# Kernel tuning notes

Measured on AMD Instinct MI355X. Metric: run time of the kernel, lower is better.

The kernel has to match this reference:

```python
"""One inference step (prompt group + sample group) of a 2-layer hybrid post-norm decoder trunk.

Per layer (DeepNorm post-norm, alpha = (2*DEPTH)**0.25):
  x <- LN_a(alpha*x + 0.5*SwiGLU_a(x))                      (macaron half-step FFN #1)
  x <- LN_m(alpha*x + W_out[ sig(g_A)*PoolBranch + sig(g_B)*GLABranch ])
  x <- LN_b(alpha*x + 0.5*SwiGLU_b(x))                      (macaron half-step FFN #2)
Both token mixers read the same normalised x through ONE combined input projection whose
columns are split into: pool input u | GLA q | GLA k | GLA v | GLA low-rank decay | GLA output
gate r | branch gate A | branch gate B.

Inputs:
  x_prompt  (BATCH, SEQ, D_MODEL)          new sequences, positions 0..SEQ-1
  x_sample  (DEC_BATCH, DEC_SEQ, D_MODEL)  new tokens at positions PAST_LEN..PAST_LEN+DEC_SEQ-1
  state_pool (DEPTH, DEC_BATCH, POOL_BUF, POOL_WIDTH)     last 15 pooling-input rows
  state_gla  (DEPTH, DEC_BATCH, GLA_HEADS, GLA_DK, GLA_DV) GLA recurrent matrix state
  weights (leading DEPTH axis).
Returns the tuple:
  y_prompt        (BATCH, SEQ, D_MODEL)
  y_sample        (DEC_BATCH, DEC_SEQ, D_MODEL)
  new_pool_prompt (DEPTH, BATCH, POOL_BUF, POOL_WIDTH)
  new_gla_prompt  (DEPTH, BATCH, GLA_HEADS, GLA_DK, GLA_DV)
  new_pool_sample (DEPTH, DEC_BATCH, POOL_BUF, POOL_WIDTH)
  new_gla_sample  (DEPTH, DEC_BATCH, GLA_HEADS, GLA_DK, GLA_DV)
"""
import math
import jax, jax.numpy as jnp
from jax import lax
import numpy as np

D_MODEL = 2048
BATCH = 4
SEQ = 2048
DEPTH = 2
DEC_BATCH = 128
DEC_SEQ = 8
PAST_LEN = 16384

POOL_WINDOWS = (2, 4, 8, 16)
POOL_GROUPS = 4
POOL_WIDTH = D_MODEL // 2
POOL_GW = POOL_WIDTH // POOL_GROUPS
POOL_OUT_GW = D_MODEL // POOL_GROUPS
POOL_BUF = max(POOL_WINDOWS) - 1
GLA_HEADS = 4
GLA_DK = D_MODEL // 2 // GLA_HEADS
GLA_DV = D_MODEL // GLA_HEADS
GLA_K = GLA_HEADS * GLA_DK
GLA_V = GLA_HEADS * GLA_DV
GLA_RANK = 16
GLA_TAU = 16.0
GLA_CHUNK = 64
D_FF = 5632
LN_EPS = 1e-5
HEAD_NORM_EPS = 1e-6
ALPHA = (2 * DEPTH) ** 0.25
BETA = (8 * DEPTH) ** -0.25
IN_WIDTH = POOL_WIDTH + 2 * GLA_K + GLA_V + GLA_RANK + GLA_V + 2 * D_MODEL


def _layer_norm(x, g, b):
    xf = x.astype(jnp.float32)
    mu = jnp.mean(xf, axis=-1, keepdims=True)
    xc = xf - mu
    var = jnp.mean(xc * xc, axis=-1, keepdims=True)
    return (xc * lax.rsqrt(var + LN_EPS) * g + b).astype(x.dtype)


def _swiglu(x, w_in, w_out):
    gate, up = jnp.split(x @ w_in, 2, axis=-1)
    return (jax.nn.silu(gate) * up) @ w_out


def _split_proj(h):
    sizes = (POOL_WIDTH, GLA_K, GLA_K, GLA_V, GLA_RANK, GLA_V, D_MODEL, D_MODEL)
    idx = [int(i) for i in np.cumsum(sizes)[:-1]]
    return jnp.split(h, idx, axis=-1)


def _pool_mixer(u, buf, start, pool_w, pool_scale):
    """u (B,T,POOL_WIDTH), buf (B,POOL_BUF,POOL_WIDTH) -> (B,T,D_MODEL), new buf."""
    B, T, P = u.shape
    ext = jnp.concatenate([buf.astype(u.dtype), u], axis=1)
    cs = jnp.cumsum(jnp.concatenate([jnp.zeros((B, 1, P), jnp.float32),
                                     ext.astype(jnp.float32)], axis=1), axis=1)
    off = POOL_BUF + 1
    pos = start + jnp.arange(T)
    outs = []
    for g, w in enumerate(POOL_WINDOWS):
        sl = slice(g * POOL_GW, (g + 1) * POOL_GW)
        win_sum = cs[:, off:off + T, sl] - cs[:, off - w:off - w + T, sl]
        cnt = jnp.minimum(w, pos + 1).astype(jnp.float32)[None, :, None]
        outs.append(win_sum / cnt - u[:, :, sl].astype(jnp.float32))
    pooled = jnp.stack(outs, axis=2).astype(u.dtype)
    y = jnp.einsum('btgc,gcd->btgd', pooled, pool_w).reshape(B, T, D_MODEL) * pool_scale
    return y, ext[:, -POOL_BUF:]


def _gla(q, k, v, loga, S0):
    """Per-token GLA recurrence S_t = diag(a_t) S_{t-1} + k_t^T v_t, o_t = q_t S_t, evaluated in chunks.
    q,k,loga (B,T,H,DK); v (B,T,H,DV); S0 (B,H,DK,DV)."""
    B, T, H, _ = q.shape
    C = math.gcd(T, GLA_CHUNK)
    n = T // C

    def to_chunks(a):
        return a.astype(jnp.float32).reshape(B, n, C, H, a.shape[-1]).transpose(1, 0, 3, 2, 4)

    mask = jnp.tril(jnp.ones((C, C), bool))[None, None, :, :, None]

    def step(S, inp):
        qc, kc, vc, lc = inp
        b = jnp.cumsum(lc, axis=2)
        o_inter = jnp.einsum('bhik,bhkv->bhiv', qc * jnp.exp(b), S)
        diff = b[:, :, :, None, :] - b[:, :, None, :, :]
        decay = jnp.exp(jnp.where(mask, diff, -jnp.inf))
        A = jnp.einsum('bhik,bhjk,bhijk->bhij', qc, kc, decay)
        o = o_inter + jnp.einsum('bhij,bhjv->bhiv', A, vc)
        b_last = b[:, :, -1:, :]
        S_new = jnp.exp(b_last[:, :, 0, :])[..., None] * S + \
            jnp.einsum('bhjk,bhjv->bhkv', kc * jnp.exp(b_last - b), vc)
        return S_new, o

    S_fin, o = lax.scan(step, S0.astype(jnp.float32),
                        (to_chunks(q), to_chunks(k), to_chunks(v), to_chunks(loga)))
    o = o.transpose(1, 0, 3, 2, 4).reshape(B, T, H, v.shape[-1])
    return o, S_fin.astype(S0.dtype)


def _token_mix(x, pool_buf, gla_state, start, w_in, pool_w, pool_scale, a_up, a_bias,
               head_g, w_gla_out, w_out):
    B, T, _ = x.shape
    u, q, k, v, a_lo, r, g_a, g_b = _split_proj(x @ w_in)
    y_a, new_buf = _pool_mixer(u, pool_buf, start, pool_w, pool_scale)
    loga = jax.nn.log_sigmoid((a_lo @ a_up + a_bias).astype(jnp.float32)) / GLA_TAU
    heads = lambda t, d: t.reshape(B, T, GLA_HEADS, d)
    o, new_S = _gla(heads(q, GLA_DK) * GLA_DK ** -0.5, heads(k, GLA_DK), heads(v, GLA_DV),
                    heads(loga, GLA_DK), gla_state)
    o = o * lax.rsqrt(jnp.mean(o * o, axis=-1, keepdims=True) + HEAD_NORM_EPS)
    o = (o.reshape(B, T, GLA_V) * head_g).astype(x.dtype)
    y_b = (o * jax.nn.silu(r)) @ w_gla_out
    merged = jax.nn.sigmoid(g_a) * y_a + jax.nn.sigmoid(g_b) * y_b
    return merged @ w_out, new_buf, new_S


def _trunk(x, pool_bufs, gla_states, start, ln_g, ln_b, w_ffn_in, w_ffn_out, w_in, pool_w,
           pool_scale, a_up, a_bias, head_g, w_gla_out, w_out):
    new_bufs, new_states = [], []
    for l in range(DEPTH):
        x = _layer_norm(ALPHA * x + 0.5 * _swiglu(x, w_ffn_in[l, 0], w_ffn_out[l, 0]),
                        ln_g[l, 0], ln_b[l, 0])
        m, nb, ns = _token_mix(x, pool_bufs[l], gla_states[l], start, w_in[l], pool_w[l],
                               pool_scale[l], a_up[l], a_bias[l], head_g[l], w_gla_out[l], w_out[l])
        x = _layer_norm(ALPHA * x + m, ln_g[l, 1], ln_b[l, 1])
        x = _layer_norm(ALPHA * x + 0.5 * _swiglu(x, w_ffn_in[l, 1], w_ffn_out[l, 1]),
                        ln_g[l, 2], ln_b[l, 2])
        new_bufs.append(nb)
        new_states.append(ns)
    return x, jnp.stack(new_bufs), jnp.stack(new_states)


def setup_inputs(seed: int = 0) -> dict:
    key = jax.random.key(seed)
    ks = jax.random.split(key, 18)
    nrm = lambda k, shape, scale: jax.random.normal(k, shape, jnp.float32) * scale
    return {
        "x_prompt": nrm(ks[0], (BATCH, SEQ, D_MODEL), 1.0),
        "x_sample": nrm(ks[1], (DEC_BATCH, DEC_SEQ, D_MODEL), 1.0),
        "state_pool": nrm(ks[2], (DEPTH, DEC_BATCH, POOL_BUF, POOL_WIDTH), 1.0),
        "state_gla": nrm(ks[3], (DEPTH, DEC_BATCH, GLA_HEADS, GLA_DK, GLA_DV), 0.5),
        "ln_g": 1.0 + nrm(ks[4], (DEPTH, 3, D_MODEL), 0.02),
        "ln_b": nrm(ks[5], (DEPTH, 3, D_MODEL), 0.01),
        "w_ffn_in": nrm(ks[6], (DEPTH, 2, D_MODEL, 2 * D_FF), D_MODEL ** -0.5),
        "w_ffn_out": nrm(ks[7], (DEPTH, 2, D_FF, D_MODEL), BETA * D_FF ** -0.5),
        "w_in": nrm(ks[8], (DEPTH, D_MODEL, IN_WIDTH), D_MODEL ** -0.5),
        "pool_w": nrm(ks[9], (DEPTH, POOL_GROUPS, POOL_GW, POOL_OUT_GW), POOL_GW ** -0.5),
        "pool_scale": 1.0 + nrm(ks[10], (DEPTH, D_MODEL), 0.02),
        "a_up": nrm(ks[11], (DEPTH, GLA_RANK, GLA_K), GLA_RANK ** -0.5),
        "a_bias": nrm(ks[12], (DEPTH, GLA_K), 0.1),
        "head_g": 1.0 + nrm(ks[13], (DEPTH, GLA_V), 0.02),
        "w_gla_out": nrm(ks[14], (DEPTH, GLA_V, D_MODEL), GLA_V ** -0.5),
        "w_out": nrm(ks[15], (DEPTH, D_MODEL, D_MODEL), BETA * D_MODEL ** -0.5),
    }


def reference(x_prompt, x_sample, state_pool, state_gla, ln_g, ln_b, w_ffn_in, w_ffn_out,
              w_in, pool_w, pool_scale, a_up, a_bias, head_g, w_gla_out, w_out):
    B = x_prompt.shape[0]
    zero_pool = jnp.zeros((DEPTH, B, POOL_BUF, POOL_WIDTH), x_prompt.dtype)
    zero_gla = jnp.zeros((DEPTH, B, GLA_HEADS, GLA_DK, GLA_DV), state_gla.dtype)
    y_prompt, new_pool_prompt, new_gla_prompt = _trunk(
        x_prompt, zero_pool, zero_gla, 0, ln_g, ln_b, w_ffn_in, w_ffn_out, w_in, pool_w,
        pool_scale, a_up, a_bias, head_g, w_gla_out, w_out)
    y_sample, new_pool_sample, new_gla_sample = _trunk(
        x_sample, state_pool, state_gla, PAST_LEN, ln_g, ln_b, w_ffn_in, w_ffn_out, w_in, pool_w,
        pool_scale, a_up, a_bias, head_g, w_gla_out, w_out)
    return (y_prompt, y_sample, new_pool_prompt, new_gla_prompt, new_pool_sample, new_gla_sample)
```

## Files before the change

### kernel.hip

```cpp
#include <hip/hip_runtime.h>
#include <cstdio>
#include <cstdint>

#ifndef MK_PER_PHASE
#define MK_PER_PHASE 0
#endif

namespace pg8 {
#define PG8_LAS __attribute__((address_space(3)))
typedef unsigned short bf16_t;
typedef short bf16x8 __attribute__((ext_vector_type(8)));
typedef float f32x4 __attribute__((ext_vector_type(4)));
typedef unsigned u32x4 __attribute__((ext_vector_type(4)));
typedef unsigned u32x2 __attribute__((ext_vector_type(2)));
constexpr int BM = 256, BK = 64, HALF = 128, HTB = HALF * BK * 2  , STAGE_BYTES = 8 * HTB, NXCD = 8, WGM = 8;

__host__ __device__ __forceinline__ int lds_byte(int r, int c) { const int st = (r >> 4) * 2 + (c >> 5), rr = r & 15, cc = c & 31, ob = rr * 64 + cc * 2; return st * 1024 + (ob ^ (((ob >> 9) & 1) << 5)); }
__host__ __device__ __forceinline__ void stage_rc(int b, int& R, int& C) { const int st = b / 1024, sb = b % 1024, swz = sb ^ (((sb >> 9) & 1) << 5); R = (st >> 1) * 16 + swz / 64; C = (st & 1) * 32 + (swz % 64) / 2; }
__host__ __device__ __forceinline__ int perm32(int rho) { const int n = rho >> 4, i = rho & 15; return 8 * (i >> 2) + 4 * n + (i & 3); }

struct Unit { int pm, pn; };
struct Gemm { const bf16_t* A; const bf16_t* Bt; int M, N, K, lda, ldb, a_shift, a_mul; };

struct StaticOrder {
    int nM, nN, nwg, G, c;
    __host__ __device__ void init(int M, int N, int G_, int c_) { nM = M / BM; nN = N / BM; nwg = nM * nN; G = G_; c = c_; }
    __host__ __device__ bool next(int i, Unit& u) const {
        const long L = (long)i * G + c; if (L >= nwg) return false;
        int wgid = (int)L; { const int q = nwg / NXCD, r = nwg % NXCD, xcd = wgid % NXCD, off = wgid / NXCD; wgid = (xcd < r ? xcd * (q + 1) : r * (q + 1) + (xcd - r) * q) + off; }
        const int nig = WGM * nN, gid = wgid / nig, fm = gid * WGM, gsz = (nM - fm) < WGM ? (nM - fm) : WGM;
        u.pm = fm + ((wgid % nig) % gsz); u.pn = (wgid % nig) / gsz; return true;
    }
    __device__ __forceinline__ void a_ready(const Unit&) const {}
    __device__ __forceinline__ void done(const Unit&) const {}
};

__device__ __forceinline__ unsigned cvt_pk_bf16(float lo, float hi) { unsigned r; asm volatile("v_cvt_pk_bf16_f32 %0, %1, %2" : "=v"(r) : "v"(lo), "v"(hi)); return r; }
__device__ __forceinline__ float bf_lo(unsigned w) { return __uint_as_float(w << 16); }
__device__ __forceinline__ float bf_hi(unsigned w) { return __uint_as_float(w & 0xffff0000u); }
__device__ __forceinline__ float sigmoidf_(float x) { return __builtin_amdgcn_rcpf(1.0f + __expf(-x)); }
__device__ __forceinline__ float siluf_(float x) { return x * sigmoidf_(x); }


struct EpiBf16 {
    static constexpr bool PERM = true;
    bf16_t* O; int ldc;
    __device__ __forceinline__ void operator()(const f32x4 (&acc)[2][2][4][2], const Unit& u, int wr, int wc, int fr, int fq) const {
        const int row0 = u.pm * BM + wr * 64 + fr, col0 = u.pn * BM + wc * 32 + 8 * fq;
#pragma unroll
        for (int ai = 0; ai < 2; ++ai)
#pragma unroll
            for (int m = 0; m < 4; ++m) { bf16_t* rowp = O + (size_t)(row0 + ai * HALF + m * 16) * ldc + col0;
#pragma unroll
                for (int bj = 0; bj < 2; ++bj) { const f32x4 v0 = acc[ai][bj][m][0], v1 = acc[ai][bj][m][1];
                    u32x4 w; w.x = cvt_pk_bf16(v0[0], v0[1]); w.y = cvt_pk_bf16(v0[2], v0[3]); w.z = cvt_pk_bf16(v1[0], v1[1]); w.w = cvt_pk_bf16(v1[2], v1[3]);
                    *(u32x4*)(rowp + bj * HALF) = w; } }
    }
};
struct EpiSwiGLU {
    static constexpr bool PERM = true;
    bf16_t* O; int ldc;
    __device__ __forceinline__ void operator()(const f32x4 (&acc)[2][2][4][2], const Unit& u, int wr, int wc, int fr, int fq) const {
        const int row0 = u.pm * BM + wr * 64 + fr, col0 = u.pn * HALF + wc * 32 + 8 * fq;
#pragma unroll
        for (int ai = 0; ai < 2; ++ai)
#pragma unroll
            for (int m = 0; m < 4; ++m) { bf16_t* rowp = O + (size_t)(row0 + ai * HALF + m * 16) * ldc + col0;
                float o[8];
#pragma unroll
                for (int n = 0; n < 2; ++n)
#pragma unroll
                    for (int e = 0; e < 4; ++e) o[4 * n + e] = siluf_(acc[ai][0][m][n][e]) * acc[ai][1][m][n][e];
                u32x4 w; w.x = cvt_pk_bf16(o[0], o[1]); w.y = cvt_pk_bf16(o[2], o[3]); w.z = cvt_pk_bf16(o[4], o[5]); w.w = cvt_pk_bf16(o[6], o[7]);
                *(u32x4*)rowp = w; }
    }
};
struct EpiResid {
    static constexpr bool PERM = false;
    float* Y; const float* resA; const float* resB; int split; float alpha, s;
    __device__ __forceinline__ void operator()(const f32x4 (&acc)[2][2][4][2], const Unit& u, int wr, int wc, int fr, int fq) const {
        const int row0 = u.pm * BM + wr * 64 + fr, col0 = u.pn * BM + wc * 32 + 4 * fq;
        const float* rbase = (u.pm * BM < split) ? resA + (size_t)row0 * 2048 : resB + (size_t)(row0 - split) * 2048;
#pragma unroll
        for (int ai = 0; ai < 2; ++ai)
#pragma unroll
            for (int m = 0; m < 4; ++m) { const size_t ro = (size_t)(ai * HALF + m * 16) * 2048 + col0; float* yp = Y + (size_t)row0 * 2048 + ro; const float* rp = rbase + ro;
#pragma unroll
                for (int bj = 0; bj < 2; ++bj)
#pragma unroll
                    for (int n = 0; n < 2; ++n) { const f32x4 r = *(const f32x4*)(rp + bj * HALF + n * 16); *(f32x4*)(yp + bj * HALF + n * 16) = r * alpha + acc[ai][bj][m][n] * s; }
                asm volatile("" ::: "memory"); }
    }
};
struct EpiUqka {
    static constexpr bool PERM = true;
    bf16_t* HQ; float* ALO;
    __device__ __forceinline__ void operator()(const f32x4 (&acc)[2][2][4][2], const Unit& u, int wr, int wc, int fr, int fq) const {
        const int row0 = u.pm * BM + wr * 64 + fr;
        if (u.pn < 12) {
            const float sc = (u.pn >= 4 && u.pn < 8) ? 0.0625f : 1.0f; const int col0 = u.pn * BM + wc * 32 + 8 * fq;
#pragma unroll
            for (int ai = 0; ai < 2; ++ai)
#pragma unroll
                for (int m = 0; m < 4; ++m) { bf16_t* rowp = HQ + (size_t)(row0 + ai * HALF + m * 16) * 3072 + col0;
#pragma unroll
                    for (int bj = 0; bj < 2; ++bj) { const f32x4 v0 = acc[ai][bj][m][0] * sc, v1 = acc[ai][bj][m][1] * sc;
                        u32x4 w; w.x = cvt_pk_bf16(v0[0], v0[1]); w.y = cvt_pk_bf16(v0[2], v0[3]); w.z = cvt_pk_bf16(v1[0], v1[1]); w.w = cvt_pk_bf16(v1[2], v1[3]);
                        *(u32x4*)(rowp + bj * HALF) = w; } }
        } else if (wc == 0 && fq < 2) {
#pragma unroll
            for (int ai = 0; ai < 2; ++ai)
#pragma unroll
                for (int m = 0; m < 4; ++m) { float* rowp = ALO + (size_t)(row0 + ai * HALF + m * 16) * 16 + 8 * fq;
                    *(f32x4*)rowp = acc[ai][0][m][0]; *(f32x4*)(rowp + 4) = acc[ai][0][m][1]; }
        }
    }
};
struct EpiRgg {
    static constexpr bool PERM = true;
    bf16_t* HR;
    __device__ __forceinline__ void operator()(const f32x4 (&acc)[2][2][4][2], const Unit& u, int wr, int wc, int fr, int fq) const {
        const int row0 = u.pm * BM + wr * 64 + fr, col0 = u.pn * BM + wc * 32 + 8 * fq; const bool is_r = u.pn < 8;
#pragma unroll
        for (int ai = 0; ai < 2; ++ai)
#pragma unroll
            for (int m = 0; m < 4; ++m) { bf16_t* rowp = HR + (size_t)(row0 + ai * HALF + m * 16) * 6144 + col0;
#pragma unroll
                for (int bj = 0; bj < 2; ++bj) { float o[8];
#pragma unroll
                    for (int n = 0; n < 2; ++n)
#pragma unroll
                        for (int e = 0; e < 4; ++e) { const float x = acc[ai][bj][m][n][e], sg = sigmoidf_(x); o[4 * n + e] = is_r ? x * sg : sg; }
                    u32x4 w; w.x = cvt_pk_bf16(o[0], o[1]); w.y = cvt_pk_bf16(o[2], o[3]); w.z = cvt_pk_bf16(o[4], o[5]); w.w = cvt_pk_bf16(o[6], o[7]);
                    *(u32x4*)(rowp + bj * HALF) = w; } }
    }
};
struct EpiPool {
    static constexpr bool PERM = true;
    bf16_t* YA; const bf16_t* HR; const float* ps;
    __device__ __forceinline__ void operator()(const f32x4 (&acc)[2][2][4][2], const Unit& u, int wr, int wc, int fr, int fq) const {
        const int row0 = u.pm * BM + wr * 64 + fr, col0 = u.pn * BM + wc * 32 + 8 * fq;
#pragma unroll
        for (int bj = 0; bj < 2; ++bj) { const f32x4 pv0 = *(const f32x4*)(ps + col0 + bj * HALF), pv1 = *(const f32x4*)(ps + col0 + bj * HALF + 4);
#pragma unroll
        for (int ai = 0; ai < 2; ++ai)
#pragma unroll
            for (int m = 0; m < 4; ++m) { const size_t r = (size_t)(row0 + ai * HALF + m * 16);
                { const u32x4 g = *(const u32x4*)(HR + r * 6144 + 2048 + col0 + bj * HALF);
                    const f32x4 v0 = acc[ai][bj][m][0] * pv0, v1 = acc[ai][bj][m][1] * pv1;
                    u32x4 w; w.x = cvt_pk_bf16(v0[0] * bf_lo(g.x), v0[1] * bf_hi(g.x)); w.y = cvt_pk_bf16(v0[2] * bf_lo(g.y), v0[3] * bf_hi(g.y));
                    w.z = cvt_pk_bf16(v1[0] * bf_lo(g.z), v1[1] * bf_hi(g.z)); w.w = cvt_pk_bf16(v1[2] * bf_lo(g.w), v1[3] * bf_hi(g.w));
                    *(u32x4*)(YA + r * 2048 + col0 + bj * HALF) = w; }
                if (m & 1) asm volatile("" ::: "memory"); } }
    }
};
struct EpiMerge {
    static constexpr bool PERM = true;
    bf16_t* MG; const bf16_t* YA; const bf16_t* HR;
    __device__ __forceinline__ void operator()(const f32x4 (&acc)[2][2][4][2], const Unit& u, int wr, int wc, int fr, int fq) const {
        const int row0 = u.pm * BM + wr * 64 + fr, col0 = u.pn * BM + wc * 32 + 8 * fq;
#pragma unroll
        for (int ai = 0; ai < 2; ++ai)
#pragma unroll
            for (int m = 0; m < 4; ++m) { const size_t r = (size_t)(row0 + ai * HALF + m * 16);
#pragma unroll
                for (int bj = 0; bj < 2; ++bj) { const u32x4 g = *(const u32x4*)(HR + r * 6144 + 4096 + col0 + bj * HALF); const u32x4 y = *(const u32x4*)(YA + r * 2048 + col0 + bj * HALF);
                    const f32x4 v0 = acc[ai][bj][m][0], v1 = acc[ai][bj][m][1];
                    u32x4 w; w.x = cvt_pk_bf16(bf_lo(y.x) + v0[0] * bf_lo(g.x), bf_hi(y.x) + v0[1] * bf_hi(g.x)); w.y = cvt_pk_bf16(bf_lo(y.y) + v0[2] * bf_lo(g.y), bf_hi(y.y) + v0[3] * bf_hi(g.y));
                    w.z = cvt_pk_bf16(bf_lo(y.z) + v1[0] * bf_lo(g.z), bf_hi(y.z) + v1[1] * bf_hi(g.z)); w.w = cvt_pk_bf16(bf_lo(y.w) + v1[2] * bf_lo(g.w), bf_hi(y.w) + v1[3] * bf_hi(g.w));
                    *(u32x4*)(MG + r * 2048 + col0 + bj * HALF) = w; }
                asm volatile("" ::: "memory"); }
    }
};

template <class Epi, class Sched, bool ALIGN_EPI = true, bool SP2 = true>
__device__ __forceinline__ void gemm_phase(PG8_LAS unsigned char* lds, const Gemm g, const Sched& S, const Epi& E) {
    int tid_ = threadIdx.x; asm volatile("" : "+v"(tid_));
    const int tid = tid_, wid = __builtin_amdgcn_readfirstlane(tid >> 6), lane = tid & 63, wr = wid >> 2, wc = wid & 3, fr = lane & 15, fq = lane >> 4;
    const int K = g.K, nt = K / BK;
    unsigned voffA[2], voffB[2];
#pragma unroll
    for (int i = 0; i < 2; ++i) { int R, C; stage_rc(tid * 16 + i * 8192, R, C); const int Rb = Epi::PERM ? ((R & ~31) + perm32(R & 31)) : R;
        voffA[i] = (unsigned)(R * g.lda + C) * 2u; voffB[i] = (unsigned)(Rb * g.ldb + C) * 2u; }
    const size_t kstep = (size_t)(BK * 2);
    const size_t hstepA = (size_t)HALF * g.lda * 2, hstepB = (size_t)HALF * g.ldb * 2;
    const size_t tstepA = 2 * hstepA, tstepB = 2 * hstepB;
    const unsigned ldsw = (unsigned)wid * 1024u;
    const int aoff = lds_byte(wr * 64 + fr, fq * 8), boff = lds_byte(wc * 32 + fr, fq * 8);
#define PG8_SA(b, h) (((b) * 2 + (h)) * HTB)
#define PG8_SB(b, h) ((4 + (b) * 2 + (h)) * HTB)
#define PG8_STAGE(bufoff, gbase, voff) do { _Pragma("unroll") for (int _i = 0; _i < 2; ++_i) \
        __builtin_amdgcn_global_load_lds((const unsigned*)((const char*)(gbase) + (voff)[_i]), (PG8_LAS unsigned*)(lds + (bufoff) + ldsw + _i * 8192), 16, 0, 0); } while (0)
#define PG8_LDA(dst, b, h) do { _Pragma("unroll") for (int m = 0; m < 4; ++m) _Pragma("unroll") for (int k = 0; k < 2; ++k) dst[m][k] = *(const PG8_LAS bf16x8*)(lds + PG8_SA(b, h) + aoff + m * 2048 + k * 1024); } while (0)
#define PG8_LDB(dst, b, h) do { _Pragma("unroll") for (int n = 0; n < 2; ++n) _Pragma("unroll") for (int k = 0; k < 2; ++k) dst[n][k] = *(const PG8_LAS bf16x8*)(lds + PG8_SB(b, h) + boff + n * 2048 + k * 1024); } while (0)
#define PG8_MMA(ai, bj, At, Bt) do { __builtin_amdgcn_s_setprio(1); _Pragma("unroll") for (int m = 0; m < 4; ++m) _Pragma("unroll") for (int n = 0; n < 2; ++n) _Pragma("unroll") for (int k = 0; k < 2; ++k) \
        acc[ai][bj][m][n] = __builtin_amdgcn_mfma_f32_16x16x32_bf16(Bt[n][k], At[m][k], acc[ai][bj][m][n], 0, 0, 0); __builtin_amdgcn_s_setprio(0); } while (0)
#define PG8_WAIT_V(n) asm volatile("s_waitcnt vmcnt(" #n ")" ::: "memory")
#define PG8_WAIT_L(n) asm volatile("s_waitcnt lgkmcnt(" #n ")" ::: "memory")
#define PG8_BAR __builtin_amdgcn_s_barrier()
#define PG8_SCHED __builtin_amdgcn_sched_barrier(0)
#define PG8_APTR(u) ((const char*)g.A + (size_t)(u).pm * tstepA + (size_t)(((u).pn >> g.a_shift) * g.a_mul) * 2)
#define PG8_BPTR(u) ((const char*)g.Bt + (size_t)(u).pn * tstepB)
    Unit cur, nxt; int ui = 0;
    if (!S.next(0, cur)) return;
    f32x4 acc[2][2][4][2];
#pragma unroll
    for (int a = 0; a < 2; ++a)
#pragma unroll
        for (int b = 0; b < 2; ++b)
#pragma unroll
            for (int m = 0; m < 4; ++m)
#pragma unroll
                for (int n = 0; n < 2; ++n) acc[a][b][m][n] = (f32x4){0.f, 0.f, 0.f, 0.f};
    bf16x8 At[4][2], B0[2][2], B1[2][2];
    const char* cA = PG8_APTR(cur); const char* cB = PG8_BPTR(cur);
    S.a_ready(cur);
    if constexpr (SP2) {
        PG8_STAGE(PG8_SB(0, 0), cB, voffB); PG8_STAGE(PG8_SB(0, 1), cB + hstepB, voffB); PG8_STAGE(PG8_SA(0, 0), cA, voffA); PG8_STAGE(PG8_SA(0, 1), cA + hstepA, voffA);
        if (wr == 1) PG8_BAR;
        PG8_WAIT_V(2); PG8_BAR;
        PG8_STAGE(PG8_SB(1, 0), cB + kstep, voffB); PG8_STAGE(PG8_SA(1, 0), cA + kstep, voffA); PG8_STAGE(PG8_SB(1, 1), cB + hstepB + kstep, voffB);
        PG8_WAIT_V(6); PG8_BAR;
    } else {
        PG8_STAGE(PG8_SB(0, 0), cB, voffB); PG8_STAGE(PG8_SA(0, 0), cA, voffA); PG8_STAGE(PG8_SB(0, 1), cB + hstepB, voffB); PG8_STAGE(PG8_SA(0, 1), cA + hstepA, voffA);
        if (wr == 1) PG8_BAR;
        PG8_WAIT_V(4); PG8_BAR;
        PG8_STAGE(PG8_SB(1, 0), cB + kstep, voffB); PG8_STAGE(PG8_SA(1, 0), cA + kstep, voffA); PG8_STAGE(PG8_SB(1, 1), cB + hstepB + kstep, voffB);
        PG8_WAIT_V(6); PG8_BAR;
    }
    for (;;) {
        const bool has_next = S.next(ui + 1, nxt);
        const char* nA = has_next ? PG8_APTR(nxt) : cA; const char* nB = has_next ? PG8_BPTR(nxt) : cB;
        for (int t = 0; t < nt; t += 2) {
            const bool last = (t == nt - 2);
            const char* a1 = cA + (size_t)(t + 1) * kstep;
            const char* a2 = last ? nA : cA + (size_t)(t + 2) * kstep; const char* b2 = last ? nB : cB + (size_t)(t + 2) * kstep;
            const char* a3 = a2 + kstep; const char* b3 = b2 + kstep;
            if (last && has_next) S.a_ready(nxt);
            if constexpr (SP2) {
            PG8_LDB(B0, 0, 0); PG8_LDB(B1, 0, 1); PG8_SCHED; PG8_LDA(At, 0, 0); PG8_STAGE(PG8_SA(1, 1), a1 + hstepA, voffA);
            PG8_WAIT_V(8); PG8_WAIT_L(0); PG8_BAR; PG8_MMA(0, 0, At, B0); PG8_MMA(0, 1, At, B1); PG8_BAR; PG8_SCHED;
            PG8_LDA(At, 0, 1); PG8_STAGE(PG8_SB(0, 0), b2, voffB); PG8_STAGE(PG8_SB(0, 1), b2 + hstepB, voffB); PG8_STAGE(PG8_SA(0, 0), a2, voffA);
            PG8_WAIT_V(8); PG8_WAIT_L(0); PG8_BAR; PG8_MMA(1, 0, At, B0); PG8_MMA(1, 1, At, B1); PG8_BAR; PG8_SCHED;
            PG8_LDB(B0, 1, 0); PG8_LDB(B1, 1, 1); PG8_SCHED; PG8_LDA(At, 1, 0); PG8_STAGE(PG8_SA(0, 1), a2 + hstepA, voffA);
            PG8_WAIT_V(8); PG8_WAIT_L(0); PG8_BAR; PG8_MMA(0, 0, At, B0); PG8_MMA(0, 1, At, B1); PG8_BAR; PG8_SCHED;
            PG8_LDA(At, 1, 1); PG8_STAGE(PG8_SB(1, 0), b3, voffB); PG8_STAGE(PG8_SB(1, 1), b3 + hstepB, voffB); PG8_STAGE(PG8_SA(1, 0), a3, voffA);
            PG8_WAIT_V(8); PG8_WAIT_L(0); PG8_BAR; PG8_MMA(1, 0, At, B0); PG8_MMA(1, 1, At, B1); PG8_BAR; PG8_SCHED;
            } else {
            PG8_LDB(B0, 0, 0); PG8_SCHED; PG8_LDA(At, 0, 0); PG8_STAGE(PG8_SA(1, 1), a1 + hstepA, voffA);
            PG8_WAIT_L(8); PG8_BAR; PG8_WAIT_L(0); PG8_MMA(0, 0, At, B0); PG8_BAR; PG8_SCHED;
            PG8_LDB(B1, 0, 1); PG8_STAGE(PG8_SB(0, 0), b2, voffB);
            PG8_BAR; PG8_WAIT_L(0); PG8_MMA(0, 1, At, B1); PG8_BAR;
            PG8_LDA(At, 0, 1); PG8_STAGE(PG8_SA(0, 0), a2, voffA);
            PG8_BAR; PG8_WAIT_L(0); PG8_MMA(1, 0, At, B0); PG8_BAR; PG8_SCHED;
            PG8_STAGE(PG8_SB(0, 1), b2 + hstepB, voffB);
            PG8_WAIT_V(6); PG8_BAR; PG8_MMA(1, 1, At, B1); PG8_BAR;
            PG8_LDB(B0, 1, 0); PG8_SCHED; PG8_LDA(At, 1, 0); PG8_STAGE(PG8_SA(0, 1), a2 + hstepA, voffA);
            PG8_WAIT_L(8); PG8_BAR; PG8_WAIT_L(0); PG8_MMA(0, 0, At, B0); PG8_BAR; PG8_SCHED;
            PG8_LDB(B1, 1, 1); PG8_STAGE(PG8_SB(1, 0), b3, voffB);
            PG8_BAR; PG8_WAIT_L(0); PG8_MMA(0, 1, At, B1); PG8_BAR;
            PG8_LDA(At, 1, 1); PG8_STAGE(PG8_SA(1, 0), a3, voffA);
            PG8_BAR; PG8_WAIT_L(0); PG8_MMA(1, 0, At, B0); PG8_BAR; PG8_SCHED;
            PG8_STAGE(PG8_SB(1, 1), b3 + hstepB, voffB);
            PG8_WAIT_V(6); PG8_BAR; PG8_MMA(1, 1, At, B1); PG8_BAR;
            }
        }
        if constexpr (ALIGN_EPI) { if (wr == 0) PG8_BAR; }
        E(acc, cur, wr, wc, fr, fq); S.done(cur);
        if (!has_next) break;
#pragma unroll
        for (int a = 0; a < 2; ++a)
#pragma unroll
            for (int b = 0; b < 2; ++b)
#pragma unroll
                for (int m = 0; m < 4; ++m)
#pragma unroll
                    for (int n = 0; n < 2; ++n) acc[a][b][m][n] = (f32x4){0.f, 0.f, 0.f, 0.f};
        cur = nxt; cA = nA; cB = nB; ++ui;
        if constexpr (ALIGN_EPI) { if (wr == 1) PG8_BAR; }
    }
    PG8_WAIT_V(0);
    if constexpr (!ALIGN_EPI) { if (wr == 0) PG8_BAR; }
    PG8_BAR;
#undef PG8_SA
#undef PG8_SB
#undef PG8_STAGE
#undef PG8_LDA
#undef PG8_LDB
#undef PG8_MMA
#undef PG8_WAIT_V
#undef PG8_WAIT_L
#undef PG8_BAR
#undef PG8_SCHED
#undef PG8_APTR
#undef PG8_BPTR
}
}

constexpr int NWAVES = 8;
constexpr int D = 2048, MP = 8192, MS = 1024, M = MP + MS;
constexpr int SEQ = 2048, NB = 4, DECB = 128, DECT = 8;
constexpr int FF = 5632, FF2 = 2 * FF, INW = 11280;
constexpr int PW = 1024, PBUF = 15;
constexpr int GH = 4, DK = 256, DV = 512, GK = 1024, GV = 2048, RANK = 16;
constexpr float LN_EPS = 1e-5f, HN_EPS = 1e-6f;
constexpr float ALPHA = 1.41421356237309515f;
constexpr int NCHUNK = 256;

constexpr size_t O_Y = 0, O_NPP = (size_t)M * D, O_NGP = O_NPP + (size_t)2 * NB * PBUF * PW, O_NPS = O_NGP + (size_t)2 * NB * GH * DK * DV,
                 O_NGS = O_NPS + (size_t)2 * DECB * PBUF * PW, O_END = O_NGS + (size_t)2 * DECB * GH * DK * DV;

constexpr size_t MiB = 1u << 20;
constexpr size_t WS_CTL = 0, CTL_ZERO_BYTES = 1 * MiB;
constexpr size_t SZ_WFI = (size_t)FF2 * D * 2, SZ_WFO = (size_t)D * FF * 2, SZ_WUQKA = (size_t)3328 * D * 2, SZ_WV = (size_t)D * D * 2, SZ_WRGG = (size_t)6144 * D * 2,
                 SZ_WPOOL = (size_t)2048 * 256 * 2, SZ_WSQ = (size_t)D * D * 2;
constexpr size_t WS_WFI = 1 * MiB;
constexpr size_t WS_WFO = WS_WFI + 4 * SZ_WFI;
constexpr size_t WS_WUQKA = WS_WFO + 4 * SZ_WFO;
constexpr size_t WS_WV = WS_WUQKA + 2 * SZ_WUQKA;
constexpr size_t WS_WRGG = WS_WV + 2 * SZ_WV;
constexpr size_t WS_WPOOL = WS_WRGG + 2 * SZ_WRGG;
constexpr size_t WS_WGO = WS_WPOOL + 2 * SZ_WPOOL;
constexpr size_t WS_WO = WS_WGO + 2 * SZ_WSQ;
constexpr size_t WS_XF = WS_WO + 2 * SZ_WSQ;
constexpr size_t WS_XB = WS_XF + (size_t)M * D * 4;
constexpr size_t WS_Y = WS_XB + (size_t)M * D * 2;
constexpr size_t WS_ACT = WS_Y + (size_t)M * D * 4;
constexpr size_t WS_HQ = WS_ACT + (size_t)M * FF * 2;
constexpr size_t WS_HR = WS_HQ + (size_t)M * 3072 * 2;
constexpr size_t WS_VT = WS_HR + (size_t)M * 6144 * 2;
constexpr size_t WS_ALO = WS_VT + (size_t)M * D * 2;
constexpr size_t WS_POOLED = WS_ALO + 1 * MiB;
constexpr size_t WS_QT = WS_POOLED + (size_t)M * 1024 * 2;
constexpr size_t WS_KT = WS_QT + (size_t)M * 1024 * 2;
constexpr size_t WS_KHT = WS_KT + (size_t)M * 1024 * 2;
constexpr size_t WS_GDEC = WS_KHT + (size_t)M * 1024 * 2;
constexpr size_t WS_ORAW = WS_GDEC + 1 * MiB;
constexpr size_t WS_OG = WS_ORAW + (size_t)M * D * 4;
constexpr size_t WS_YA = WS_OG + (size_t)M * D * 2;
constexpr size_t WS_MG = WS_YA + (size_t)M * D * 2;
constexpr size_t WS_END = WS_MG + (size_t)M * D * 2;
constexpr int CW_BAR = 4096;
constexpr int CW_QUEUE = 16384;

constexpr int RING_BYTES = 135168;
constexpr int LDSCTL_OFF = RING_BYTES, MISC_OFF = LDSCTL_OFF + 320;
constexpr int LDS_BYTES = 147456;

#define GAS __attribute__((address_space(1)))
#define LAS __attribute__((address_space(3)))
typedef unsigned short bf16;
typedef unsigned v4u __attribute__((ext_vector_type(4)));
typedef unsigned v2u __attribute__((ext_vector_type(2)));
typedef float f32x4 __attribute__((ext_vector_type(4)));
typedef float f32x2 __attribute__((ext_vector_type(2)));
typedef short bf16x8 __attribute__((ext_vector_type(8)));
typedef short bf16x4 __attribute__((ext_vector_type(4)));
typedef GAS unsigned gu32;
#define RLX_AGENT __ATOMIC_RELAXED, __HIP_MEMORY_SCOPE_AGENT
#define LDS_WAIT() asm volatile("s_waitcnt lgkmcnt(0)" ::: "memory")
#define VM_WAIT() asm volatile("s_waitcnt vmcnt(0)" ::: "memory")
__device__ __forceinline__ unsigned f2bf(float f) { unsigned u = __builtin_bit_cast(unsigned, f); return (u + 0x7fffu + ((u >> 16) & 1u)) >> 16; }
__device__ __forceinline__ unsigned pk2(float lo, float hi) { return pg8::cvt_pk_bf16(lo, hi); }
__device__ __forceinline__ float bf2f(bf16 b) { return __uint_as_float(((unsigned)b) << 16); }

#define XB_TMO      128
#define XB_XCNT(j)  (256  + 64 * (j))
#define XB_XSUB(j)  (1280 + 64 * (j))
#define XB_XGEN(j)  (2304 + 64 * (j))
#define XB_TOP      3328
#define XB_TOPGEN   3392
#define XCD_BAR_WORDS 3456
#define XB_SPIN_CAP (1u << 20)

__device__ __forceinline__ unsigned xb_ld(unsigned* p)              { return __hip_atomic_load(p, __ATOMIC_RELAXED, __HIP_MEMORY_SCOPE_AGENT); }
__device__ __forceinline__ unsigned xb_add(unsigned* p, unsigned v) { return __hip_atomic_fetch_add(p, v, __ATOMIC_RELAXED, __HIP_MEMORY_SCOPE_AGENT); }
__device__ __forceinline__ unsigned xb_xcc_id() { return (unsigned)__builtin_amdgcn_s_getreg((3 << 11) | 20) & 0xFu; }
#define XB_SPIN(cond, bar) do { unsigned _sp = 0; while (cond) { __builtin_amdgcn_s_sleep(1); \
    if ((++_sp & 255u) == 0u) { if (xb_ld(&(bar)[XB_TMO])) break; if (_sp > XB_SPIN_CAP) { atomicAdd(&(bar)[XB_TMO], 1u); break; } } } } while (0)

struct XcdBarrier { unsigned* bar; unsigned x; volatile LAS unsigned* st; };

__device__ __forceinline__ XcdBarrier xcd_barrier_post(unsigned* bar, volatile LAS unsigned* st) {
    XcdBarrier b; b.bar = bar; b.x = xb_xcc_id(); b.st = st;
    if (threadIdx.x == 0) (void)xb_add(&bar[XB_XCNT(b.x)], 1u);
    return b;
}
__device__ __forceinline__ void xcd_barrier_complete(unsigned* bar, unsigned x, unsigned& nloc, unsigned& nx) {
    const unsigned G = gridDim.x * gridDim.y * gridDim.z;
    unsigned sum, cnt, mine, sp = 0u;
    for (;;) {
        sum = 0u; cnt = 0u; mine = 0u;
#pragma unroll
        for (unsigned j = 0; j < 16; ++j) { const unsigned c = xb_ld(&bar[XB_XCNT(j)]); sum += c; cnt += (c > 0u) ? 1u : 0u; mine = (j == x) ? c : mine; }
        if (sum == G) break;
        __builtin_amdgcn_s_sleep(1);
        if ((++sp & 255u) == 0u) { if (xb_ld(&bar[XB_TMO])) break; if (sp > XB_SPIN_CAP) { atomicAdd(&bar[XB_TMO], 1u); break; } }
    }
    nloc = mine > 0u ? mine : 1u; nx = cnt > 0u ? cnt : 1u;
}
__device__ __forceinline__ void xcd_barrier(const XcdBarrier& b) {
    asm volatile("s_waitcnt vmcnt(0)" ::: "memory");
    __syncthreads();
    if (threadIdx.x == 0) {
        unsigned* bar = b.bar;
        __builtin_amdgcn_s_waitcnt(0);
        unsigned nloc = b.st[0], nx = b.st[1];
        if (nloc == 0u) { xcd_barrier_complete(bar, b.x, nloc, nx); b.st[0] = nloc; b.st[1] = nx; }
        const unsigned old = xb_add(&bar[XB_XSUB(b.x)], 1u);
        const unsigned gen = old / nloc;
        if (old + 1u == (gen + 1u) * nloc) {
            __builtin_amdgcn_fence(__ATOMIC_RELEASE, "agent");
            asm volatile("s_waitcnt vmcnt(0)" ::: "memory");
            const unsigned og = xb_add(&bar[XB_TOP], 1u);
            const unsigned tg = og / nx;
            if (og + 1u == (tg + 1u) * nx) xb_add(&bar[XB_TOPGEN], 1u);
            else XB_SPIN(xb_ld(&bar[XB_TOPGEN]) == tg, bar);
            __builtin_amdgcn_fence(__ATOMIC_ACQUIRE, "agent");
            xb_add(&bar[XB_XGEN(b.x)], 1u);
            asm volatile("s_waitcnt vmcnt(0)" ::: "memory");
        } else {
            XB_SPIN(xb_ld(&bar[XB_XGEN(b.x)]) == gen, bar);
            __builtin_amdgcn_fence(__ATOMIC_ACQUIRE, "agent");
            asm volatile("s_waitcnt vmcnt(0)" ::: "memory");
        }
    }
    __syncthreads();
}

struct Args { const float* in[16]; float* out; unsigned char* ws; int ph_lo, ph_hi; };
extern __shared__ __attribute__((aligned(16))) unsigned char lds_raw[];
constexpr int TAB_OFF = LDSCTL_OFF + 64;
#define LDSB ((LAS unsigned char*)lds_raw)
__device__ __forceinline__ GAS unsigned char* tab_ptr(int i) {
    volatile LAS unsigned* t = (volatile LAS unsigned*)(LDSB + TAB_OFF) + 2 * i;
    const unsigned lo = __builtin_amdgcn_readfirstlane(t[0]), hi = __builtin_amdgcn_readfirstlane(t[1]);
    return (GAS unsigned char*)(((unsigned long long)hi << 32) | lo);
}
#define TP(T, i) ((T*)tab_ptr(i))
#define TID ((int)threadIdx.x)
#define LANE ((int)(threadIdx.x & 63))
#define WAVE (__builtin_amdgcn_readfirstlane((int)(threadIdx.x >> 6)))
#define GRID ((int)gridDim.x)
#define BID ((int)blockIdx.x)
struct Frame {};
__device__ __forceinline__ int opaque_tid() { int t = threadIdx.x; asm volatile("" : "+v"(t)); return t; }
#define PHASE_IDS const int tid_o = opaque_tid(), lane_o = tid_o & 63, wave_o = __builtin_amdgcn_readfirstlane(tid_o >> 6)
__device__ __forceinline__ float wave_sum(float v) {
#pragma unroll
    for (int o = 1; o < 64; o <<= 1) v += __shfl_xor(v, o);
    return v;
}

__device__ __forceinline__ void transpose_item(const float* W, int ldw, int k0, int n0, bf16* WT, int ldd, int dst_row0, LAS float* scr, int lane) {
#pragma unroll 8
    for (int i = 0; i < 32; ++i) { const int kk = 2 * i + (lane >> 5); scr[kk * 33 + (lane & 31)] = W[(size_t)(k0 + kk) * ldw + n0 + (lane & 31)]; }
    LDS_WAIT(); asm volatile("" ::: "memory");
    const int c = lane & 7;
#pragma unroll
    for (int j = 0; j < 4; ++j) { const int n = (lane >> 3) + 8 * j; const LAS float* s = scr + (8 * c) * 33 + n;
        v4u o; o.x = pk2(s[0 * 33], s[1 * 33]); o.y = pk2(s[2 * 33], s[3 * 33]); o.z = pk2(s[4 * 33], s[5 * 33]); o.w = pk2(s[6 * 33], s[7 * 33]);
        *(GAS v4u*)(WT + (size_t)(dst_row0 + n) * ldd + k0 + 8 * c) = o; }
    LDS_WAIT(); asm volatile("" ::: "memory");
}
constexpr int IT_FI = (D / 64) * (FF2 / 32);
constexpr int IT_FO = (FF / 64) * (D / 32);
constexpr int IT_UQK = (D / 64) * (3072 / 32);
constexpr int IT_ALO = (D / 64);
constexpr int IT_V = (D / 64) * (2048 / 32);
constexpr int IT_RGG = (D / 64) * (6144 / 32);
constexpr int IT_POOL = 4 * (256 / 64) * (512 / 32);
constexpr int IT_SQ = (D / 64) * (D / 32);
constexpr int IT_LAYER = 2 * IT_FI + 2 * IT_FO + IT_UQK + IT_ALO + IT_V + IT_RGG + IT_POOL + 2 * IT_SQ;

__device__ __forceinline__ void p0_prologue(Frame& F) {
    PHASE_IDS;
    unsigned char* const ws = TP(unsigned char, 17);
    LAS float* scr = (LAS float*)(LDSB + wave_o * 16384);
    const int gw = BID * NWAVES + wave_o, NGW = GRID * NWAVES;
    const float* w_ffn_in = TP(const float, 6); const float* w_ffn_out = TP(const float, 7); const float* w_in = TP(const float, 8); const float* pool_w = TP(const float, 9);
    const float* w_gla_out = TP(const float, 14); const float* w_out = TP(const float, 15);
    for (int it = gw; it < 2 * IT_LAYER; it += NGW) {
        const int l = it / IT_LAYER; int r = it % IT_LAYER;
        if (r < 2 * IT_FI) { const int f = r / IT_FI; r %= IT_FI; const int nblk = FF2 / 32, kb = r / nblk, nb = r % nblk, n0 = 32 * nb, seg = n0 / FF, c = n0 % FF;
            transpose_item(w_ffn_in + (size_t)(l * 2 + f) * D * FF2, FF2, 64 * kb, n0, (bf16*)(ws + WS_WFI + (size_t)(l * 2 + f) * SZ_WFI), D, 256 * (c / 128) + 128 * seg + (c % 128), scr, lane_o); continue; }
        r -= 2 * IT_FI;
        if (r < 2 * IT_FO) { const int f = r / IT_FO; r %= IT_FO; const int nblk = D / 32, kb = r / nblk, nb = r % nblk;
            transpose_item(w_ffn_out + (size_t)(l * 2 + f) * FF * D, D, 64 * kb, 32 * nb, (bf16*)(ws + WS_WFO + (size_t)(l * 2 + f) * SZ_WFO), FF, 32 * nb, scr, lane_o); continue; }
        r -= 2 * IT_FO;
        const float* wi = w_in + (size_t)l * D * INW;
        if (r < IT_UQK) { const int nblk = 3072 / 32, kb = r / nblk, nb = r % nblk;
            transpose_item(wi, INW, 64 * kb, 32 * nb, (bf16*)(ws + WS_WUQKA + (size_t)l * SZ_WUQKA), D, 32 * nb, scr, lane_o); continue; }
        r -= IT_UQK;
        if (r < IT_ALO) { transpose_item(wi, INW, 64 * r, 5120, (bf16*)(ws + WS_WUQKA + (size_t)l * SZ_WUQKA), D, 3072, scr, lane_o); continue; }
        r -= IT_ALO;
        if (r < IT_V) { const int nblk = 2048 / 32, kb = r / nblk, nb = r % nblk;
            transpose_item(wi, INW, 64 * kb, 3072 + 32 * nb, (bf16*)(ws + WS_WV + (size_t)l * SZ_WV), D, 32 * nb, scr, lane_o); continue; }
        r -= IT_V;
        if (r < IT_RGG) { const int nblk = 6144 / 32, kb = r / nblk, nb = r % nblk;
            transpose_item(wi, INW, 64 * kb, 5136 + 32 * nb, (bf16*)(ws + WS_WRGG + (size_t)l * SZ_WRGG), D, 32 * nb, scr, lane_o); continue; }
        r -= IT_RGG;
        if (r < IT_POOL) { const int g = r / 64, rr = r % 64, kb = rr / 16, nb = rr % 16;
            transpose_item(pool_w + (size_t)(l * 4 + g) * 256 * 512, 512, 64 * kb, 32 * nb, (bf16*)(ws + WS_WPOOL + (size_t)l * SZ_WPOOL), 256, g * 512 + 32 * nb, scr, lane_o); continue; }
        r -= IT_POOL;
        if (r < IT_SQ) { const int nblk = D / 32, kb = r / nblk, nb = r % nblk;
            transpose_item(w_gla_out + (size_t)l * D * D, D, 64 * kb, 32 * nb, (bf16*)(ws + WS_WGO + (size_t)l * SZ_WSQ), D, 32 * nb, scr, lane_o); continue; }
        r -= IT_SQ;
        { const int nblk = D / 32, kb = r / nblk, nb = r % nblk;
            transpose_item(w_out + (size_t)l * D * D, D, 64 * kb, 32 * nb, (bf16*)(ws + WS_WO + (size_t)l * SZ_WSQ), D, 32 * nb, scr, lane_o); }
    }
    for (int l = 0; l < 2; ++l) { GAS v4u* z = (GAS v4u*)(ws + WS_WUQKA + (size_t)l * SZ_WUQKA + (size_t)3104 * D * 2); const int n16 = (3328 - 3104) * D * 2 / 16;
        for (int i = gw * 64 + lane_o; i < n16; i += NGW * 64) z[i] = (v4u){0u, 0u, 0u, 0u}; }
    const float* xp = TP(const float, 0); const float* xs = TP(const float, 1); bf16* XB = (bf16*)(ws + WS_XB);
    for (int m = gw; m < M; m += NGW) { const float* src = m < MP ? xp + (size_t)m * D : xs + (size_t)(m - MP) * D;
        const GAS f32x4* xr = (const GAS f32x4*)src + lane_o; GAS v2u* o8 = (GAS v2u*)(XB + (size_t)m * D) + lane_o;
#pragma unroll
        for (int j = 0; j < 8; ++j) { const f32x4 v = xr[64 * j]; o8[64 * j] = (v2u){pk2(v.x, v.y), pk2(v.z, v.w)}; } }
}

__device__ __forceinline__ void ln_phase(Frame& F, const float* Y, const float* g, const float* b, float* outF, bf16* outB) {
    PHASE_IDS;
    const int gw = BID * NWAVES + wave_o, NGW = GRID * NWAVES;
    for (int m = gw; m < M; m += NGW) {
        const GAS f32x4* xr = (const GAS f32x4*)(Y + (size_t)m * D) + lane_o;
        f32x4 v[8]; float s = 0.f;
#pragma unroll
        for (int j = 0; j < 8; ++j) { v[j] = xr[64 * j]; s += (v[j].x + v[j].y) + (v[j].z + v[j].w); }
        const float mean = wave_sum(s) * (1.f / D); float s2 = 0.f;
#pragma unroll
        for (int j = 0; j < 8; ++j) { v[j] = v[j] - mean; s2 += (v[j].x * v[j].x + v[j].y * v[j].y) + (v[j].z * v[j].z + v[j].w * v[j].w); }
        const float rstd = 1.f / sqrtf(wave_sum(s2) * (1.f / D) + LN_EPS);
        GAS f32x4* of = (GAS f32x4*)(outF + (size_t)m * D) + lane_o;
#pragma unroll
        for (int j = 0; j < 8; ++j) { const f32x4 gg = *((const f32x4*)g + lane_o + 64 * j), bb = *((const f32x4*)b + lane_o + 64 * j);
            v[j] = v[j] * rstd * gg + bb; of[64 * j] = v[j]; }
        if (outB) { GAS v2u* o8 = (GAS v2u*)(outB + (size_t)m * D) + lane_o;
#pragma unroll
            for (int j = 0; j < 8; ++j) o8[64 * j] = (v2u){pk2(v[j].x, v[j].y), pk2(v[j].z, v[j].w)}; }
    }
}

__device__ __forceinline__ void prepass_phase(Frame& F, int l) {
    PHASE_IDS;
    unsigned char* const ws = TP(unsigned char, 17); float* const outp = TP(float, 16);
    LAS float* tile = (LAS float*)(LDSB + wave_o * 16640);
    const int gw = BID * NWAVES + wave_o, NGW = GRID * NWAVES, lane = lane_o;
    const bf16* HQ = (const bf16*)(ws + WS_HQ); const float* ALO = (const float*)(ws + WS_ALO);
    bf16* QT = (bf16*)(ws + WS_QT); bf16* KT = (bf16*)(ws + WS_KT); bf16* KHT = (bf16*)(ws + WS_KHT); bf16* PO = (bf16*)(ws + WS_POOLED); float* GD = (float*)(ws + WS_GDEC);
    const float* state_pool = TP(const float, 2) + (size_t)l * DECB * PBUF * PW; const float* a_up = TP(const float, 11) + (size_t)l * RANK * GK; const float* a_bias = TP(const float, 12) + (size_t)l * GK;
    float* NPP = outp + O_NPP + (size_t)l * NB * PBUF * PW; float* NPS = outp + O_NPS + (size_t)l * DECB * PBUF * PW;
    for (int it = gw; it < 4096; it += NGW) {
        const bool samp = it >= 2048; const int r = it & 2047, cb = r & 15, cid = r >> 4;
        const int b = samp ? cid : (cid >> 5), ci = samp ? 0 : (cid & 31);
        const int t0 = samp ? MP + 8 * b : b * SEQ + 64 * ci, ntok = samp ? 8 : 64, pos0 = samp ? 0 : 64 * ci;
        const int c = 64 * cb + lane;
        float aup[16];
#pragma unroll
        for (int j = 0; j < 16; ++j) aup[j] = a_up[j * GK + c];
        const float ab = a_bias[c];
        float alo[16];
        { const int tr = lane < ntok ? lane : ntok - 1; const GAS f32x4* ap = (const GAS f32x4*)(ALO + (size_t)(t0 + tr) * 16);
#pragma unroll
          for (int j = 0; j < 4; ++j) { const f32x4 v = ap[j]; alo[4 * j] = v.x; alo[4 * j + 1] = v.y; alo[4 * j + 2] = v.z; alo[4 * j + 3] = v.w; } }
        const int w = 2 << (c >> 8);
        float wsum = 0.f;
        for (int j = 1; j < w; ++j) { const int p = pos0 - j;
            float e;
            if (p >= 0) e = bf2f(HQ[(size_t)(t0 - j) * 3072 + c]);
            else e = samp ? state_pool[((size_t)b * PBUF + (PBUF + p)) * PW + c] : 0.f;
            wsum += e; }
        if (samp) { for (int j = 0; j < 7; ++j) NPS[((size_t)b * PBUF + j) * PW + c] = state_pool[((size_t)b * PBUF + 8 + j) * PW + c]; }
        float bs = 0.f;
#pragma unroll 1
        for (int tb = 0; tb < ntok; tb += 8) {
            float uu[8], qq[8], kk[8], uo[8];
#pragma unroll
            for (int j = 0; j < 8; ++j) { const size_t row = (size_t)(t0 + tb + j);
                uu[j] = bf2f(HQ[row * 3072 + c]); qq[j] = bf2f(HQ[row * 3072 + 1024 + c]); kk[j] = bf2f(HQ[row * 3072 + 2048 + c]);
                const int p = pos0 + tb + j - w + 1;
                if (p >= 0) uo[j] = bf2f(HQ[(size_t)(t0 + tb + j - w + 1) * 3072 + c]);
                else uo[j] = samp ? state_pool[((size_t)b * PBUF + (PBUF + p)) * PW + c] : 0.f; }
#pragma unroll
            for (int j = 0; j < 8; ++j) { const int t = tb + j;
                float z = ab;
#pragma unroll
                for (int r = 0; r < 16; ++r) z += __uint_as_float(__builtin_amdgcn_readlane(__float_as_uint(alo[r]), t)) * aup[r];
                const float la = -(fmaxf(-z, 0.f) + log1pf(__expf(-fabsf(z)))) * 0.0625f;
                bs += la;
                const size_t row = (size_t)(t0 + t);
                const float uq = uu[j], qv = qq[j], kv = kk[j];
                const float eb = __expf(bs), enb = __expf(-bs);
                QT[row * 1024 + c] = (bf16)f2bf(qv * eb);
                const float kt = kv * enb;
                KT[row * 1024 + c] = (bf16)f2bf(kt);
                tile[lane * 65 + t] = kt;
                wsum += uq;
                const int pos = pos0 + t; const float cnt = samp ? (float)w : (float)(pos + 1 < w ? pos + 1 : w);
                PO[row * 1024 + c] = (bf16)f2bf(wsum / cnt - uq);
                wsum -= uo[j];
                if (samp) NPS[((size_t)b * PBUF + 7 + t) * PW + c] = uq;
                else if (ci == 31 && t >= 49) NPP[((size_t)b * PBUF + (t - 49)) * PW + c] = uq;
            }
        }
        const float gl = __expf(bs);
        GD[(size_t)((samp ? 128 : 0) + cid) * 1024 + c] = gl;
        LDS_WAIT(); asm volatile("" ::: "memory");
        const int tg = lane & 7;
#pragma unroll
        for (int i = 0; i < 8; ++i) { const int ch = 8 * i + (lane >> 3); const float gch = __shfl(gl, ch);
            if (8 * tg < ntok) { const LAS float* s = tile + ch * 65 + 8 * tg;
                v4u o; o.x = pk2(s[0] * gch, s[1] * gch); o.y = pk2(s[2] * gch, s[3] * gch); o.z = pk2(s[4] * gch, s[5] * gch); o.w = pk2(s[6] * gch, s[7] * gch);
                *(GAS v4u*)(KHT + (size_t)(64 * cb + ch) * M + t0 + 8 * tg) = o; } }
        LDS_WAIT(); asm volatile("" ::: "memory");
    }
}

#define BAR_LDS() do { asm volatile("s_waitcnt lgkmcnt(0)" ::: "memory"); __builtin_amdgcn_s_barrier(); asm volatile("" ::: "memory"); } while (0)
constexpr int GL_QS = 0, GL_ROW = 528, GL_KT = GL_QS + 64 * GL_ROW, GL_KH = GL_KT + 64 * GL_ROW, GL_KH_STRIDE = 144, GL_AL = GL_KH + 256 * GL_KH_STRIDE, GL_AL_STRIDE = 144,
              GL_G = GL_AL + 64 * GL_AL_STRIDE, GL_END = GL_G + 1024;
static_assert(GL_END <= RING_BYTES, "GLA LDS");
__device__ __forceinline__ void gla_prompt_unit(Frame& F, int l, int u) {
    PHASE_IDS;
    unsigned char* const ws = TP(unsigned char, 17);
    const int b = u >> 4, h = (u >> 2) & 3, vq = u & 3, w = wave_o, lane = lane_o, l15 = lane & 15, q = lane >> 4, tid = tid_o;
    const bf16* QT = (const bf16*)(ws + WS_QT); const bf16* KT = (const bf16*)(ws + WS_KT); const bf16* KHT = (const bf16*)(ws + WS_KHT); const bf16* VT = (const bf16*)(ws + WS_VT);
    const float* GD = (const float*)(ws + WS_GDEC); float* ORAW = (float*)(ws + WS_ORAW);
    const int vcol0 = h * 512 + vq * 128 + 16 * w;
    LAS unsigned char* lds = LDSB;
    f32x4 S[16];
#pragma unroll
    for (int i = 0; i < 16; ++i) S[i] = (f32x4){0.f, 0.f, 0.f, 0.f};
    v4u rq[4], rk[4], rh[4]; f32x4 rg = (f32x4){0.f, 0.f, 0.f, 0.f}; bf16x8 vfn[2];
#define GLP_LOAD(CI) do { const int t0n = b * SEQ + 64 * (CI); \
        _Pragma("unroll") for (int i = 0; i < 4; ++i) { const int p = tid + 512 * i, row = p >> 5, cs = p & 31; \
            rq[i] = *(const GAS v4u*)(QT + (size_t)(t0n + row) * 1024 + h * 256 + cs * 8); rk[i] = *(const GAS v4u*)(KT + (size_t)(t0n + row) * 1024 + h * 256 + cs * 8); } \
        _Pragma("unroll") for (int i = 0; i < 4; ++i) { const int p = tid + 512 * i, row = p >> 3, cs = p & 7; \
            rh[i] = *(const GAS v4u*)(KHT + (size_t)(h * 256 + row) * M + t0n + cs * 8); } \
        if (tid < 64) rg = *(const GAS f32x4*)(GD + (size_t)(b * 32 + (CI)) * 1024 + h * 256 + 4 * tid); \
        _Pragma("unroll") for (int s = 0; s < 2; ++s) vfn[s] = *(const GAS bf16x8*)(VT + (size_t)(vcol0 + l15) * M + t0n + 32 * s + 8 * q); } while (0)
    GLP_LOAD(0);
#pragma unroll 1
    for (int ci = 0; ci < 32; ++ci) {
        const int t0 = b * SEQ + 64 * ci;
        BAR_LDS();
#pragma unroll
        for (int i = 0; i < 4; ++i) { const int p = tid + 512 * i, row = p >> 5, cs = p & 31;
            *(LAS v4u*)(lds + GL_QS + row * GL_ROW + cs * 16) = rq[i]; *(LAS v4u*)(lds + GL_KT + row * GL_ROW + cs * 16) = rk[i]; }
#pragma unroll
        for (int i = 0; i < 4; ++i) { const int p = tid + 512 * i, row = p >> 3, cs = p & 7; *(LAS v4u*)(lds + GL_KH + row * GL_KH_STRIDE + cs * 16) = rh[i]; }
        if (tid < 64) *(LAS f32x4*)(lds + GL_G + 16 * tid) = rg;
        bf16x8 vf[2]; vf[0] = vfn[0]; vf[1] = vfn[1];
        if (ci + 1 < 32) GLP_LOAD(ci + 1);
        BAR_LDS();
        {
            const int it = w >> 1;
#pragma unroll
            for (int jj = 0; jj < 2; ++jj) { const int jt = 2 * (w & 1) + jj;
                f32x4 acc = (f32x4){0.f, 0.f, 0.f, 0.f};
                if (jt <= it) {
#pragma unroll
                    for (int sh = 0; sh < 2; ++sh) {
                        bf16x8 af[4], bfr[4];
#pragma unroll
                        for (int s = 0; s < 4; ++s) { af[s] = *(const LAS bf16x8*)(lds + GL_QS + (16 * it + l15) * GL_ROW + (32 * (4 * sh + s) + 8 * q) * 2);
                            bfr[s] = *(const LAS bf16x8*)(lds + GL_KT + (16 * jt + l15) * GL_ROW + (32 * (4 * sh + s) + 8 * q) * 2); }
                        __builtin_amdgcn_sched_barrier(0);
#pragma unroll
                        for (int s = 0; s < 4; ++s) acc = __builtin_amdgcn_mfma_f32_16x16x32_bf16(af[s], bfr[s], acc, 0, 0, 0);
                        __builtin_amdgcn_sched_barrier(0);
                    }
                }
#pragma unroll
                for (int r = 0; r < 4; ++r) { const int i = 16 * it + 4 * q + r, j = 16 * jt + l15; const float v = (j <= i) ? acc[r] : 0.f;
                    *(LAS bf16*)(lds + GL_AL + i * GL_AL_STRIDE + j * 2) = (bf16)f2bf(v); }
            }
        }
        BAR_LDS();
        f32x4 oT[4];
#pragma unroll
        for (int it = 0; it < 4; ++it) oT[it] = (f32x4){0.f, 0.f, 0.f, 0.f};
        {
            v2u qlo[2][4], qhi[2][4];
#define GLP_QF(buf, s) do { _Pragma("unroll") for (int it = 0; it < 4; ++it) { const LAS unsigned char* qp = lds + GL_QS + (16 * it + l15) * GL_ROW + (32 * (s) + 4 * q) * 2; \
                qlo[buf][it] = *(const LAS v2u*)qp; qhi[buf][it] = *(const LAS v2u*)(qp + 32); } } while (0)
            GLP_QF(0, 0);
#pragma unroll
            for (int s = 0; s < 8; ++s) {
                if (s + 1 < 8) GLP_QF((s + 1) & 1, s + 1);
                __builtin_amdgcn_sched_barrier(0);
                bf16x8 sf; { const f32x4 x0 = S[2 * s], x1 = S[2 * s + 1]; v4u wv; wv.x = pk2(x0[0], x0[1]); wv.y = pk2(x0[2], x0[3]); wv.z = pk2(x1[0], x1[1]); wv.w = pk2(x1[2], x1[3]); sf = __builtin_bit_cast(bf16x8, wv); }
#pragma unroll
                for (int it = 0; it < 4; ++it) {
                    const bf16x8 qf = __builtin_bit_cast(bf16x8, (v4u){qlo[s & 1][it].x, qlo[s & 1][it].y, qhi[s & 1][it].x, qhi[s & 1][it].y});
                    oT[it] = __builtin_amdgcn_mfma_f32_16x16x32_bf16(sf, qf, oT[it], 0, 0, 0);
                }
                __builtin_amdgcn_sched_barrier(0);
            }
#undef GLP_QF
        }
        {
            bf16x8 af[2][4];
#pragma unroll
            for (int s = 0; s < 2; ++s)
#pragma unroll
                for (int it = 0; it < 4; ++it) af[s][it] = *(const LAS bf16x8*)(lds + GL_AL + (16 * it + l15) * GL_AL_STRIDE + (32 * s + 8 * q) * 2);
            __builtin_amdgcn_sched_barrier(0);
#pragma unroll
            for (int s = 0; s < 2; ++s)
#pragma unroll
                for (int it = 0; it < 4; ++it) oT[it] = __builtin_amdgcn_mfma_f32_16x16x32_bf16(vf[s], af[s][it], oT[it], 0, 0, 0);
        }
#pragma unroll
        for (int it = 0; it < 4; ++it) *(GAS f32x4*)(ORAW + (size_t)(t0 + 16 * it + l15) * 2048 + vcol0 + 4 * q) = oT[it];
        {
            bf16x8 kf[2][2][2]; f32x4 gv[2][2];
#define GLP_KF(buf, kg) do { _Pragma("unroll") for (int kk = 0; kk < 2; ++kk) { const int kt = 2 * (kg) + kk; gv[buf][kk] = *(const LAS f32x4*)(lds + GL_G + (16 * kt + 4 * q) * 4); \
                _Pragma("unroll") for (int s = 0; s < 2; ++s) kf[buf][kk][s] = *(const LAS bf16x8*)(lds + GL_KH + (16 * kt + l15) * GL_KH_STRIDE + (32 * s + 8 * q) * 2); } } while (0)
            GLP_KF(0, 0);
#pragma unroll
            for (int kg = 0; kg < 8; ++kg) {
                if (kg + 1 < 8) GLP_KF((kg + 1) & 1, kg + 1);
                __builtin_amdgcn_sched_barrier(0);
#pragma unroll
                for (int kk = 0; kk < 2; ++kk) { const int kt = 2 * kg + kk;
                    f32x4 acc = S[kt] * gv[kg & 1][kk];
#pragma unroll
                    for (int s = 0; s < 2; ++s) acc = __builtin_amdgcn_mfma_f32_16x16x32_bf16(kf[kg & 1][kk][s], vf[s], acc, 0, 0, 0);
                    S[kt] = acc; }
                __builtin_amdgcn_sched_barrier(0);
            }
#undef GLP_KF
        }
    }
#undef GLP_LOAD
    float* NG = TP(float, 16) + O_NGP + ((size_t)((l * NB + b) * GH + h) * DK) * DV;
#pragma unroll
    for (int kt = 0; kt < 16; ++kt)
#pragma unroll
        for (int r = 0; r < 4; ++r) NG[(size_t)(16 * kt + 4 * q + r) * DV + vq * 128 + 16 * w + l15] = S[kt][r];
    BAR_LDS();
}

constexpr int GS_REC = 0, GS_REC_STRIDE = 20  , GS_A = 256 * GS_REC_STRIDE * 4, GS_KT = GS_A + 64 * 4, GS_RED = GS_KT + 8 * 257 * 4, GS_END = GS_RED + 4 * 8 * 512 * 4;
static_assert(GS_END <= RING_BYTES, "GLA sample LDS");
__device__ __forceinline__ void gla_sample_unit(Frame& F, int l, int u) {
    PHASE_IDS;
    unsigned char* const ws = TP(unsigned char, 17);
    const int b = u >> 2, h = u & 3, tid = tid_o;
    const bf16* QT = (const bf16*)(ws + WS_QT); const bf16* KT = (const bf16*)(ws + WS_KT); const bf16* KHT = (const bf16*)(ws + WS_KHT); const bf16* VT = (const bf16*)(ws + WS_VT);
    const float* GD = (const float*)(ws + WS_GDEC); float* ORAW = (float*)(ws + WS_ORAW);
    const float* S0 = TP(const float, 3) + ((size_t)((l * DECB + b) * GH + h) * DK) * DV; float* S1 = TP(float, 16) + O_NGS + ((size_t)((l * DECB + b) * GH + h) * DK) * DV;
    LAS float* rec = (LAS float*)(LDSB + GS_REC);
    LAS float* Am = (LAS float*)(LDSB + GS_A);
    LAS float* kts = (LAS float*)(LDSB + GS_KT);
    LAS float* red = (LAS float*)(LDSB + GS_RED);
    const int row0 = MP + 8 * b;
    const int c4 = tid & 127, kq = tid >> 7;
    const GAS f32x4* sp = (const GAS f32x4*)(S0 + (size_t)(64 * kq) * DV) + c4; GAS f32x4* dp = (GAS f32x4*)(S1 + (size_t)(64 * kq) * DV) + c4;
    f32x4 cur[8], nxt[8];
#pragma unroll
    for (int j = 0; j < 8; ++j) cur[j] = __builtin_nontemporal_load(sp + (size_t)j * (DV / 4));
    __syncthreads();
    { const int i = tid >> 6, k4 = (tid & 63) * 4;
      const v2u qw = *(const GAS v2u*)(QT + (size_t)(row0 + i) * 1024 + h * 256 + k4); const v2u kw = *(const GAS v2u*)(KT + (size_t)(row0 + i) * 1024 + h * 256 + k4);
      rec[(k4 + 0) * GS_REC_STRIDE + i] = pg8::bf_lo(qw.x); rec[(k4 + 1) * GS_REC_STRIDE + i] = pg8::bf_hi(qw.x); rec[(k4 + 2) * GS_REC_STRIDE + i] = pg8::bf_lo(qw.y); rec[(k4 + 3) * GS_REC_STRIDE + i] = pg8::bf_hi(qw.y);
      kts[i * 257 + k4 + 0] = pg8::bf_lo(kw.x); kts[i * 257 + k4 + 1] = pg8::bf_hi(kw.x); kts[i * 257 + k4 + 2] = pg8::bf_lo(kw.y); kts[i * 257 + k4 + 3] = pg8::bf_hi(kw.y); }
    if (tid < 256) { const int k = tid; const v4u kh = *(const GAS v4u*)(KHT + (size_t)(h * 256 + k) * M + row0);
      LAS float* rp = rec + k * GS_REC_STRIDE + 8;
      rp[0] = pg8::bf_lo(kh.x); rp[1] = pg8::bf_hi(kh.x); rp[2] = pg8::bf_lo(kh.y); rp[3] = pg8::bf_hi(kh.y); rp[4] = pg8::bf_lo(kh.z); rp[5] = pg8::bf_hi(kh.z); rp[6] = pg8::bf_lo(kh.w); rp[7] = pg8::bf_hi(kh.w);
      rp[8] = GD[(size_t)(128 + b) * 1024 + h * 256 + k]; }
    float vv[8][4];
#pragma unroll
    for (int e = 0; e < 4; ++e) { const v4u t = *(const GAS v4u*)(VT + (size_t)(h * 512 + 4 * c4 + e) * M + row0);
        vv[0][e] = pg8::bf_lo(t.x); vv[1][e] = pg8::bf_hi(t.x); vv[2][e] = pg8::bf_lo(t.y); vv[3][e] = pg8::bf_hi(t.y); vv[4][e] = pg8::bf_lo(t.z); vv[5][e] = pg8::bf_hi(t.z); vv[6][e] = pg8::bf_lo(t.w); vv[7][e] = pg8::bf_hi(t.w); }
    __syncthreads();
    if (tid < 64) { const int i = tid >> 3, j = tid & 7; float s = 0.f;
      if (j <= i) for (int k = 0; k < 256; ++k) s += rec[k * GS_REC_STRIDE + i] * kts[j * 257 + k];
      Am[tid] = s; }
    f32x4 o[8];
#pragma unroll
    for (int i = 0; i < 8; ++i) o[i] = (f32x4){0.f, 0.f, 0.f, 0.f};
#pragma unroll 1
    for (int kb = 0; kb < 8; ++kb) {
        if (kb + 1 < 8) {
#pragma unroll
            for (int j = 0; j < 8; ++j) nxt[j] = __builtin_nontemporal_load(sp + (size_t)(8 * (kb + 1) + j) * (DV / 4));
        }
#pragma unroll
        for (int j = 0; j < 8; ++j) {
            const int kk = 8 * kb + j; const f32x4 s0 = cur[j];
            const LAS f32x4* rp = (const LAS f32x4*)(rec + (64 * kq + kk) * GS_REC_STRIDE);
            const f32x4 q0 = rp[0], q1 = rp[1], k0 = rp[2], k1 = rp[3]; const float g = rec[(64 * kq + kk) * GS_REC_STRIDE + 16];
            f32x4 sn = s0 * g;
#pragma unroll
            for (int jj = 0; jj < 4; ++jj) { const f32x4 v = (f32x4){vv[jj][0], vv[jj][1], vv[jj][2], vv[jj][3]}; sn += v * k0[jj]; }
#pragma unroll
            for (int jj = 0; jj < 4; ++jj) { const f32x4 v = (f32x4){vv[4 + jj][0], vv[4 + jj][1], vv[4 + jj][2], vv[4 + jj][3]}; sn += v * k1[jj]; }
#pragma unroll
            for (int i = 0; i < 4; ++i) { o[i] += s0 * q0[i]; o[4 + i] += s0 * q1[i]; }
            __builtin_nontemporal_store(sn, dp + (size_t)kk * (DV / 4));
        }
#pragma unroll
        for (int j = 0; j < 8; ++j) cur[j] = nxt[j];
    }
#pragma unroll
    for (int i = 0; i < 8; ++i) *(LAS f32x4*)(red + ((kq * 8 + i) * 512 + 4 * c4)) = o[i];
    __syncthreads();
#pragma unroll
    for (int rr = 0; rr < 2; ++rr) { const int idx = tid + 512 * rr, i = idx >> 7, cg = idx & 127;
        f32x4 acc = *(const LAS f32x4*)(red + ((0 * 8 + i) * 512 + 4 * cg)) + *(const LAS f32x4*)(red + ((1 * 8 + i) * 512 + 4 * cg)) + *(const LAS f32x4*)(red + ((2 * 8 + i) * 512 + 4 * cg)) + *(const LAS f32x4*)(red + ((3 * 8 + i) * 512 + 4 * cg));
#pragma unroll
        for (int j = 0; j < 8; ++j) { const float aij = (j <= i) ? Am[i * 8 + j] : 0.f; acc += (f32x4){vv[j][0], vv[j][1], vv[j][2], vv[j][3]} * aij; }
        *(GAS f32x4*)(ORAW + (size_t)(row0 + i) * 2048 + h * 512 + 4 * cg) = acc; }
}

__device__ __forceinline__ void postnorm_phase(Frame& F, int l) {
    PHASE_IDS;
    unsigned char* const ws = TP(unsigned char, 17);
    const int gw = BID * NWAVES + wave_o, NGW = GRID * NWAVES, lane = lane_o;
    const float* ORAW = (const float*)(ws + WS_ORAW); const bf16* HR = (const bf16*)(ws + WS_HR); bf16* OG = (bf16*)(ws + WS_OG); const float* hg = TP(const float, 13) + (size_t)l * GV;
    for (int m = gw; m < M; m += NGW) {
        const GAS f32x4* orow = (const GAS f32x4*)(ORAW + (size_t)m * 2048);
        f32x4 v[8]; float rs[4];
#pragma unroll
        for (int hh = 0; hh < 4; ++hh) { v[2 * hh] = orow[hh * 128 + lane]; v[2 * hh + 1] = orow[hh * 128 + 64 + lane];
            float s = 0.f;
#pragma unroll
            for (int e = 0; e < 4; ++e) s += v[2 * hh][e] * v[2 * hh][e] + v[2 * hh + 1][e] * v[2 * hh + 1][e];
            rs[hh] = 1.f / sqrtf(wave_sum(s) * (1.f / 512.f) + HN_EPS); }
#pragma unroll
        for (int j = 0; j < 8; ++j) { const int col = (j >> 1) * 512 + (j & 1) * 256 + 4 * lane;
            const f32x4 g4 = *(const f32x4*)(hg + col); const v2u rw = *(const GAS v2u*)(HR + (size_t)m * 6144 + col);
            const f32x4 x = v[j] * rs[j >> 1] * g4;
            *(GAS v2u*)(OG + (size_t)m * 2048 + col) = (v2u){pk2(x[0] * pg8::bf_lo(rw.x), x[1] * pg8::bf_hi(rw.x)), pk2(x[2] * pg8::bf_lo(rw.y), x[3] * pg8::bf_hi(rw.y))}; }
    }
}

constexpr int N_PHASES = 27;
#ifndef REP_P0
#define REP_P0 1
#endif
#ifndef REP_FFI
#define REP_FFI 1
#endif
#ifndef REP_FFO
#define REP_FFO 1
#endif
#ifndef REP_LN
#define REP_LN 1
#endif
#ifndef REP_MIXIN
#define REP_MIXIN 1
#endif
#ifndef REP_PRE
#define REP_PRE 1
#endif
#ifndef REP_GLA
#define REP_GLA 1
#endif
#ifndef REP_POST
#define REP_POST 1
#endif
#ifndef REP_GLAP
#define REP_GLAP 1
#endif
#ifndef REP_GLAS
#define REP_GLAS 1
#endif
#ifndef REP_GO
#define REP_GO 1
#endif
#ifndef REP_WO
#define REP_WO 1
#endif
#define WSP(T, off) ((T*)(TP(unsigned char, 17) + (off)))
__global__ void __launch_bounds__(NWAVES * 64, 2) mega_fwd(Args args) {
    Frame F;
    for (int u = TID; u < (LDS_BYTES - LDSCTL_OFF) / 4; u += NWAVES * 64) ((LAS unsigned*)(LDSB + LDSCTL_OFF))[u] = 0u;
    __syncthreads();
    if (TID == 0) {
        LAS unsigned long long* tab = (LAS unsigned long long*)(LDSB + TAB_OFF);
#pragma unroll
        for (int i = 0; i < 16; ++i) tab[i] = (unsigned long long)args.in[i];
        tab[16] = (unsigned long long)args.out; tab[17] = (unsigned long long)args.ws;
    }
    const int lo = args.ph_lo, hi = args.ph_hi;
    __syncthreads();
    if (hi - lo > 1) (void)xcd_barrier_post(WSP(unsigned, WS_CTL) + CW_BAR, (volatile LAS unsigned*)(LDSB + MISC_OFF) + 8);
#define IN(k) (lo <= (k) && (k) < hi)
#define GRIDBAR() do { XcdBarrier bar_; bar_.bar = WSP(unsigned, WS_CTL) + CW_BAR; bar_.x = xb_xcc_id(); bar_.st = (volatile LAS unsigned*)(LDSB + MISC_OFF) + 8; xcd_barrier(bar_); } while (0)
#define REPEAT(n) _Pragma("unroll 1") for (int rep_ = 0; rep_ < (n); ++rep_)
#define REPBAR() do { if (rep_) GRIDBAR(); } while (0)
#define SEAM(k) do { if (IN(k) && IN((k) + 1)) { XcdBarrier bar_; bar_.bar = WSP(unsigned, WS_CTL) + CW_BAR; bar_.x = xb_xcc_id(); bar_.st = (volatile LAS unsigned*)(LDSB + MISC_OFF) + 8; xcd_barrier(bar_); } } while (0)
    int ph = 0;
#ifndef SKIP_P0
    if (IN(ph)) REPEAT(REP_P0) { REPBAR(); p0_prologue(F); }
#endif
    SEAM(ph); ++ph;
#pragma unroll 1
    for (int l = 0; l < 2; ++l) {
#pragma unroll 1
        for (int f = 0; f < 2; ++f) {
            if (IN(ph)) REPEAT(REP_FFI) { REPBAR();
#ifndef SKIP_FFI
                pg8::Gemm g{WSP(const bf16, WS_XB), WSP(const bf16, WS_WFI + (size_t)(l * 2 + f) * SZ_WFI), M, FF2, D, D, D, 31, 0};
                pg8::StaticOrder S; S.init(M, FF2, GRID, BID);
                pg8::EpiSwiGLU E{WSP(bf16, WS_ACT), FF};
                pg8::gemm_phase<pg8::EpiSwiGLU, pg8::StaticOrder>(LDSB, g, S, E);
#endif
            } SEAM(ph); ++ph;
            if (IN(ph)) REPEAT(REP_FFO) { REPBAR();
#ifndef SKIP_FFO
                pg8::Gemm g{WSP(const bf16, WS_ACT), WSP(const bf16, WS_WFO + (size_t)(l * 2 + f) * SZ_WFO), M, D, FF, FF, FF, 31, 0};
                pg8::StaticOrder S; S.init(M, D, GRID, BID);
                const bool first = (l == 0 && f == 0);
                pg8::EpiResid E{WSP(float, WS_Y), first ? TP(const float, 0) : WSP(const float, WS_XF), first ? TP(const float, 1) : WSP(const float, WS_XF) + (size_t)MP * D, MP, ALPHA, 0.5f};
                pg8::gemm_phase<pg8::EpiResid, pg8::StaticOrder>(LDSB, g, S, E);
#endif
            } SEAM(ph); ++ph;
            if (IN(ph)) REPEAT(REP_LN) { REPBAR();
#ifndef SKIP_LN
                const int idx = (f == 0) ? 0 : 2; const bool fin = (l == 1 && f == 1);
                ln_phase(F, WSP(const float, WS_Y), TP(const float, 4) + (size_t)(l * 3 + idx) * D, TP(const float, 5) + (size_t)(l * 3 + idx) * D, fin ? TP(float, 16) + O_Y : WSP(float, WS_XF), fin ? nullptr : WSP(bf16, WS_XB));
#endif
            } SEAM(ph); ++ph;
            if (f == 0) {
                if (IN(ph)) REPEAT(REP_MIXIN) { REPBAR();
#ifndef SKIP_UQKA
                    { pg8::Gemm g{WSP(const bf16, WS_XB), WSP(const bf16, WS_WUQKA + (size_t)l * SZ_WUQKA), M, 3328, D, D, D, 31, 0};
                      pg8::StaticOrder S; S.init(M, 3328, GRID, BID);
                      pg8::EpiUqka E{WSP(bf16, WS_HQ), WSP(float, WS_ALO)};
                      pg8::gemm_phase<pg8::EpiUqka, pg8::StaticOrder>(LDSB, g, S, E); }
#endif
#ifndef SKIP_RGG
                    { pg8::Gemm g{WSP(const bf16, WS_XB), WSP(const bf16, WS_WRGG + (size_t)l * SZ_WRGG), M, 6144, D, D, D, 31, 0};
                      pg8::StaticOrder S; S.init(M, 6144, GRID, (BID + GRID - 208) % GRID);
                      pg8::EpiRgg E{WSP(bf16, WS_HR)};
                      pg8::gemm_phase<pg8::EpiRgg, pg8::StaticOrder>(LDSB, g, S, E); }
#endif
#ifndef SKIP_VT
                    { pg8::Gemm g{WSP(const bf16, WS_WV + (size_t)l * SZ_WV), WSP(const bf16, WS_XB), D, M, D, D, D, 31, 0};
                      pg8::StaticOrder S; S.init(D, M, GRID, (BID + GRID - 48) % GRID);
                      pg8::EpiBf16 E{WSP(bf16, WS_VT), M};
                      pg8::gemm_phase<pg8::EpiBf16, pg8::StaticOrder>(LDSB, g, S, E); }
#endif
                } SEAM(ph); ++ph;
#ifndef SKIP_PRE
                if (IN(ph)) REPEAT(REP_PRE) { REPBAR(); prepass_phase(F, l); }
#endif
                SEAM(ph); ++ph;
                if (IN(ph)) REPEAT(REP_GLA) { REPBAR();
#ifndef SKIP_GLAP
                    if (BID < 64) { _Pragma("unroll 1") for (int rp_ = 0; rp_ < REP_GLAP; ++rp_) gla_prompt_unit(F, l, BID); }
#endif
                    LAS unsigned* qslot = (LAS unsigned*)(LDSB + LDSCTL_OFF);
                    _Pragma("unroll 1") for (int rs_ = 0; rs_ < REP_GLAS; ++rs_)
                    for (;;) {
                        __syncthreads();
                        if (TID == 0) qslot[0] = __hip_atomic_fetch_add(WSP(unsigned, WS_CTL) + CW_QUEUE + 64 * (l + 2 * rep_ + 4 * rs_), 1u, RLX_AGENT);
                        __syncthreads();
                        const unsigned u = ((volatile LAS unsigned*)qslot)[0];
                        if (u >= 512u) break;
#ifndef SKIP_GLAS
                        gla_sample_unit(F, l, (int)u);
#endif
                    }
                } SEAM(ph); ++ph;
                if (IN(ph)) REPEAT(REP_POST) { REPBAR();
#ifndef SKIP_POSTN
                    postnorm_phase(F, l);
#endif
                    __syncthreads();
#ifndef SKIP_POOL
                    int kpool = 256; asm volatile("" : "+s"(kpool));
                    pg8::Gemm g{WSP(const bf16, WS_POOLED), WSP(const bf16, WS_WPOOL + (size_t)l * SZ_WPOOL), M, D, kpool, 1024, 256, 1, 256};
                    pg8::StaticOrder S; S.init(M, D, GRID, BID);
                    pg8::EpiPool E{WSP(bf16, WS_YA), WSP(const bf16, WS_HR), TP(const float, 10) + (size_t)l * D};
                    pg8::gemm_phase<pg8::EpiPool, pg8::StaticOrder>(LDSB, g, S, E);
#endif
                } SEAM(ph); ++ph;
                if (IN(ph)) REPEAT(REP_GO) { REPBAR();
#ifndef SKIP_GO
                    pg8::Gemm g{WSP(const bf16, WS_OG), WSP(const bf16, WS_WGO + (size_t)l * SZ_WSQ), M, D, D, D, D, 31, 0};
                    pg8::StaticOrder S; S.init(M, D, GRID, BID);
                    pg8::EpiMerge E{WSP(bf16, WS_MG), WSP(const bf16, WS_YA), WSP(const bf16, WS_HR)};
                    pg8::gemm_phase<pg8::EpiMerge, pg8::StaticOrder>(LDSB, g, S, E);
#endif
                } SEAM(ph); ++ph;
                if (IN(ph)) REPEAT(REP_WO) { REPBAR();
#ifndef SKIP_WO
                    pg8::Gemm g{WSP(const bf16, WS_MG), WSP(const bf16, WS_WO + (size_t)l * SZ_WSQ), M, D, D, D, D, 31, 0};
                    pg8::StaticOrder S; S.init(M, D, GRID, BID);
                    pg8::EpiResid E{WSP(float, WS_Y), WSP(const float, WS_XF), WSP(const float, WS_XF) + (size_t)MP * D, MP, ALPHA, 1.0f};
                    pg8::gemm_phase<pg8::EpiResid, pg8::StaticOrder>(LDSB, g, S, E);
#endif
                } SEAM(ph); ++ph;
#ifndef SKIP_LN2
                if (IN(ph)) { ln_phase(F, WSP(const float, WS_Y), TP(const float, 4) + (size_t)(l * 3 + 1) * D, TP(const float, 5) + (size_t)(l * 3 + 1) * D, WSP(float, WS_XF), WSP(bf16, WS_XB)); }
#endif
                SEAM(ph); ++ph;
            }
        }
    }
#undef IN
#undef SEAM
}

extern "C" void kernel_launch(void* const* d_in, const int* in_sizes, int n_in, void* d_out, int out_size, void* d_ws, size_t ws_size, hipStream_t stream) {
    static int grid = 0;
    if (grid == 0) {
        if (n_in != 16 || (size_t)out_size != O_END || ws_size < WS_END) { fprintf(stderr, "kernel_launch: unexpected shapes (n_in %d out %d ws %zu need %zu)\n", n_in, out_size, ws_size, (size_t)WS_END); grid = -1; return; }
        int dev = 0, cus = 0, per_cu = 0;
        if (hipGetDevice(&dev) != hipSuccess || hipDeviceGetAttribute(&cus, hipDeviceAttributeMultiprocessorCount, dev) != hipSuccess) { grid = -1; return; }
        if (hipFuncSetAttribute((const void*)mega_fwd, hipFuncAttributeMaxDynamicSharedMemorySize, LDS_BYTES) != hipSuccess) { fprintf(stderr, "kernel_launch: hipFuncSetAttribute failed\n"); grid = -1; return; }
        if (hipOccupancyMaxActiveBlocksPerMultiprocessor(&per_cu, (const void*)mega_fwd, NWAVES * 64, LDS_BYTES) != hipSuccess || per_cu < 1)
            fprintf(stderr, "kernel_launch: occupancy query reports %d workgroups per CU\n", per_cu);
        (void)hipGetLastError();
        grid = cus;
    }
    if (grid < 0) return;
    if (hipMemsetAsync((char*)d_ws + WS_CTL, 0, CTL_ZERO_BYTES, stream) != hipSuccess) return;
    Args a{};
    for (int i = 0; i < 16; ++i) a.in[i] = (const float*)d_in[i];
    a.out = (float*)d_out; a.ws = (unsigned char*)d_ws;
#if MK_PER_PHASE
    for (int p = 0; p < N_PHASES; ++p) { a.ph_lo = p; a.ph_hi = p + 1; hipLaunchKernelGGL(mega_fwd, dim3(grid), dim3(NWAVES * 64), LDS_BYTES, stream, a); }
#else
    a.ph_lo = 0; a.ph_hi = N_PHASES;
    hipLaunchKernelGGL(mega_fwd, dim3(grid), dim3(NWAVES * 64), LDS_BYTES, stream, a);
#endif
}
```

Measured before the change: 5.129 ms.

## Fold LayerNorm into GEMM epilogues via row statistics and weight-side constants

Removes the standalone LayerNorm phases between GEMMs. Residual epilogues now write both fp32 and bf16 un-normalised outputs and accumulate per-row sum and sum-of-squares with atomics. Downstream GEMMs consume the raw bf16 activations against gamma-scaled weights, then apply mean and rstd plus precomputed column constants (sum of scaled weights, beta·W) in their epilogues. This cuts the grid-wide LN passes and their barriers (27 to 22 phases), at the cost of extra atomics, more epilogue math, and a numerical risk from computing variance as E[x²]−mean² and skipping normalisation before the bf16 cast.

```diff
diff --git a/kernel.hip b/kernel.hip
--- a/kernel.hip
+++ b/kernel.hip
@@ -13,6 +13,7 @@
 typedef float f32x4 __attribute__((ext_vector_type(4)));
 typedef unsigned u32x4 __attribute__((ext_vector_type(4)));
 typedef unsigned u32x2 __attribute__((ext_vector_type(2)));
+typedef float f32x2 __attribute__((ext_vector_type(2)));
 constexpr int BM = 256, BK = 64, HALF = 128, HTB = HALF * BK * 2  , STAGE_BYTES = 8 * HTB, NXCD = 8, WGM = 8;
 
 __host__ __device__ __forceinline__ int lds_byte(int r, int c) { const int st = (r >> 4) * 2 + (c >> 5), rr = r & 15, cc = c & 31, ob = rr * 64 + cc * 2; return st * 1024 + (ob ^ (((ob >> 9) & 1) << 5)); }
@@ -42,97 +43,142 @@
 __device__ __forceinline__ float siluf_(float x) { return x * sigmoidf_(x); }
 
 
-struct EpiBf16 {
+struct LnFold {
+    const float* stat;
+    const float* c1; const float* c2;
+    __device__ __forceinline__ void row_stats(int row, float& mu, float& rstd) const {
+        if (stat) { const f32x2 s = *(const f32x2*)(stat + 2 * (size_t)row); mu = s.x * (1.0f / 2048.0f); const float var = s.y * (1.0f / 2048.0f) - mu * mu; rstd = __builtin_amdgcn_rsqf(var + 1e-5f); }
+        else { mu = 0.f; rstd = 1.f; }
+    }
+};
+struct EpiVT {
     static constexpr bool PERM = true;
-    bf16_t* O; int ldc;
+    bf16_t* O; int ldc; LnFold L;
     __device__ __forceinline__ void operator()(const f32x4 (&acc)[2][2][4][2], const Unit& u, int wr, int wc, int fr, int fq) const {
         const int row0 = u.pm * BM + wr * 64 + fr, col0 = u.pn * BM + wc * 32 + 8 * fq;
 #pragma unroll
-        for (int ai = 0; ai < 2; ++ai)
-#pragma unroll
-            for (int m = 0; m < 4; ++m) { bf16_t* rowp = O + (size_t)(row0 + ai * HALF + m * 16) * ldc + col0;
-#pragma unroll
-                for (int bj = 0; bj < 2; ++bj) { const f32x4 v0 = acc[ai][bj][m][0], v1 = acc[ai][bj][m][1];
-                    u32x4 w; w.x = cvt_pk_bf16(v0[0], v0[1]); w.y = cvt_pk_bf16(v0[2], v0[3]); w.z = cvt_pk_bf16(v1[0], v1[1]); w.w = cvt_pk_bf16(v1[2], v1[3]);
-                    *(u32x4*)(rowp + bj * HALF) = w; } }
+        for (int bj = 0; bj < 2; ++bj) {
+            float mu[8], rs[8];
+#pragma unroll
+            for (int e = 0; e < 8; ++e) L.row_stats(col0 + bj * HALF + e, mu[e], rs[e]);
+#pragma unroll
+            for (int ai = 0; ai < 2; ++ai)
+#pragma unroll
+                for (int m = 0; m < 4; ++m) { const int r = row0 + ai * HALF + m * 16; const float a1 = L.c1[r], a2 = L.c2[r];
+                    float o[8];
+#pragma unroll
+                    for (int n = 0; n < 2; ++n)
+#pragma unroll
+                        for (int e = 0; e < 4; ++e) o[4 * n + e] = rs[4 * n + e] * (acc[ai][bj][m][n][e] - mu[4 * n + e] * a1) + a2;
+                    u32x4 w; w.x = cvt_pk_bf16(o[0], o[1]); w.y = cvt_pk_bf16(o[2], o[3]); w.z = cvt_pk_bf16(o[4], o[5]); w.w = cvt_pk_bf16(o[6], o[7]);
+                    *(u32x4*)(O + (size_t)r * ldc + col0 + bj * HALF) = w; }
+        }
     }
 };
 struct EpiSwiGLU {
     static constexpr bool PERM = true;
-    bf16_t* O; int ldc;
+    bf16_t* O; int ldc; LnFold L;
     __device__ __forceinline__ void operator()(const f32x4 (&acc)[2][2][4][2], const Unit& u, int wr, int wc, int fr, int fq) const {
-        const int row0 = u.pm * BM + wr * 64 + fr, col0 = u.pn * HALF + wc * 32 + 8 * fq;
+        const int row0 = u.pm * BM + wr * 64 + fr, col0 = u.pn * HALF + wc * 32 + 8 * fq, brow0 = u.pn * BM + wc * 32 + 8 * fq;
+        f32x4 cg1[2], cg2[2], cu1[2], cu2[2];
+#pragma unroll
+        for (int n = 0; n < 2; ++n) { cg1[n] = *(const f32x4*)(L.c1 + brow0 + 4 * n); cg2[n] = *(const f32x4*)(L.c2 + brow0 + 4 * n); cu1[n] = *(const f32x4*)(L.c1 + brow0 + HALF + 4 * n); cu2[n] = *(const f32x4*)(L.c2 + brow0 + HALF + 4 * n); }
 #pragma unroll
         for (int ai = 0; ai < 2; ++ai)
 #pragma unroll
-            for (int m = 0; m < 4; ++m) { bf16_t* rowp = O + (size_t)(row0 + ai * HALF + m * 16) * ldc + col0;
+            for (int m = 0; m < 4; ++m) { const int r = row0 + ai * HALF + m * 16; float mu, rs; L.row_stats(r, mu, rs);
                 float o[8];
 #pragma unroll
                 for (int n = 0; n < 2; ++n)
 #pragma unroll
-                    for (int e = 0; e < 4; ++e) o[4 * n + e] = siluf_(acc[ai][0][m][n][e]) * acc[ai][1][m][n][e];
+                    for (int e = 0; e < 4; ++e) { const float gt = rs * (acc[ai][0][m][n][e] - mu * cg1[n][e]) + cg2[n][e], up = rs * (acc[ai][1][m][n][e] - mu * cu1[n][e]) + cu2[n][e]; o[4 * n + e] = siluf_(gt) * up; }
                 u32x4 w; w.x = cvt_pk_bf16(o[0], o[1]); w.y = cvt_pk_bf16(o[2], o[3]); w.z = cvt_pk_bf16(o[4], o[5]); w.w = cvt_pk_bf16(o[6], o[7]);
-                *(u32x4*)rowp = w; }
+                *(u32x4*)(O + (size_t)r * ldc + col0) = w; }
     }
 };
 struct EpiResid {
-    static constexpr bool PERM = false;
-    float* Y; const float* resA; const float* resB; int split; float alpha, s;
+    static constexpr bool PERM = true;
+    float* Y; bf16_t* YB; float* stat_new;
+    const float* xA; const float* xB; int split;
+    const float* stat_old; const float* g; const float* b;
+    float alpha, s;
     __device__ __forceinline__ void operator()(const f32x4 (&acc)[2][2][4][2], const Unit& u, int wr, int wc, int fr, int fq) const {
-        const int row0 = u.pm * BM + wr * 64 + fr, col0 = u.pn * BM + wc * 32 + 4 * fq;
-        const float* rbase = (u.pm * BM < split) ? resA + (size_t)row0 * 2048 : resB + (size_t)(row0 - split) * 2048;
+        const int row0 = u.pm * BM + wr * 64 + fr, col0 = u.pn * BM + wc * 32 + 8 * fq;
+        const float* xbase = (u.pm * BM < split) ? xA + (size_t)row0 * 2048 : xB + (size_t)(row0 - split) * 2048;
 #pragma unroll
         for (int ai = 0; ai < 2; ++ai)
 #pragma unroll
-            for (int m = 0; m < 4; ++m) { const size_t ro = (size_t)(ai * HALF + m * 16) * 2048 + col0; float* yp = Y + (size_t)row0 * 2048 + ro; const float* rp = rbase + ro;
-#pragma unroll
-                for (int bj = 0; bj < 2; ++bj)
-#pragma unroll
-                    for (int n = 0; n < 2; ++n) { const f32x4 r = *(const f32x4*)(rp + bj * HALF + n * 16); *(f32x4*)(yp + bj * HALF + n * 16) = r * alpha + acc[ai][bj][m][n] * s; }
+            for (int m = 0; m < 4; ++m) { const int r = row0 + ai * HALF + m * 16;
+                float mu = 0.f, rs = 1.f;
+                if (stat_old) { const f32x2 st = *(const f32x2*)(stat_old + 2 * (size_t)r); mu = st.x * (1.0f / 2048.0f); rs = __builtin_amdgcn_rsqf(st.y * (1.0f / 2048.0f) - mu * mu + 1e-5f); }
+                float a = 0.f, q = 0.f;
+#pragma unroll
+                for (int bj = 0; bj < 2; ++bj) { const size_t off = (size_t)r * 2048 + col0 + bj * HALF;
+                    f32x4 res[2];
+                    if (stat_old) {
+#pragma unroll
+                        for (int n = 0; n < 2; ++n) { const f32x4 gg = *(const f32x4*)(g + col0 + bj * HALF + 4 * n), bb = *(const f32x4*)(b + col0 + bj * HALF + 4 * n); const f32x4 yo = *(const f32x4*)(Y + off + 4 * n); res[n] = (yo - mu) * rs * gg + bb; } }
+                    else {
+#pragma unroll
+                        for (int n = 0; n < 2; ++n) res[n] = *(const f32x4*)(xbase + (size_t)(ai * HALF + m * 16) * 2048 + col0 + bj * HALF + 4 * n); }
+                    f32x4 yn[2];
+#pragma unroll
+                    for (int n = 0; n < 2; ++n) { yn[n] = res[n] * alpha + acc[ai][bj][m][n] * s; *(f32x4*)(Y + off + 4 * n) = yn[n];
+                        a += (yn[n][0] + yn[n][1]) + (yn[n][2] + yn[n][3]); q += (yn[n][0] * yn[n][0] + yn[n][1] * yn[n][1]) + (yn[n][2] * yn[n][2] + yn[n][3] * yn[n][3]); }
+                    u32x4 w; w.x = cvt_pk_bf16(yn[0][0], yn[0][1]); w.y = cvt_pk_bf16(yn[0][2], yn[0][3]); w.z = cvt_pk_bf16(yn[1][0], yn[1][1]); w.w = cvt_pk_bf16(yn[1][2], yn[1][3]);
+                    *(u32x4*)(YB + off) = w; }
+                a += __shfl_xor(a, 16); a += __shfl_xor(a, 32); q += __shfl_xor(q, 16); q += __shfl_xor(q, 32);
+                if (fq == 0) { float* sp = stat_new + 2 * (size_t)r;
+                    __hip_atomic_fetch_add(sp, a, __ATOMIC_RELAXED, __HIP_MEMORY_SCOPE_AGENT); __hip_atomic_fetch_add(sp + 1, q, __ATOMIC_RELAXED, __HIP_MEMORY_SCOPE_AGENT); }
                 asm volatile("" ::: "memory"); }
     }
 };
 struct EpiUqka {
     static constexpr bool PERM = true;
-    bf16_t* HQ; float* ALO;
+    bf16_t* HQ; float* ALO; LnFold L;
     __device__ __forceinline__ void operator()(const f32x4 (&acc)[2][2][4][2], const Unit& u, int wr, int wc, int fr, int fq) const {
-        const int row0 = u.pm * BM + wr * 64 + fr;
-        if (u.pn < 12) {
-            const float sc = (u.pn >= 4 && u.pn < 8) ? 0.0625f : 1.0f; const int col0 = u.pn * BM + wc * 32 + 8 * fq;
+        const int row0 = u.pm * BM + wr * 64 + fr, col0 = u.pn * BM + wc * 32 + 8 * fq;
+        const float sc = (u.pn >= 4 && u.pn < 8) ? 0.0625f : 1.0f;
+#pragma unroll
+        for (int bj = 0; bj < 2; ++bj) {
+            f32x4 k1[2], k2[2];
+#pragma unroll
+            for (int n = 0; n < 2; ++n) { k1[n] = *(const f32x4*)(L.c1 + col0 + bj * HALF + 4 * n); k2[n] = *(const f32x4*)(L.c2 + col0 + bj * HALF + 4 * n); }
 #pragma unroll
             for (int ai = 0; ai < 2; ++ai)
 #pragma unroll
-                for (int m = 0; m < 4; ++m) { bf16_t* rowp = HQ + (size_t)(row0 + ai * HALF + m * 16) * 3072 + col0;
-#pragma unroll
-                    for (int bj = 0; bj < 2; ++bj) { const f32x4 v0 = acc[ai][bj][m][0] * sc, v1 = acc[ai][bj][m][1] * sc;
-                        u32x4 w; w.x = cvt_pk_bf16(v0[0], v0[1]); w.y = cvt_pk_bf16(v0[2], v0[3]); w.z = cvt_pk_bf16(v1[0], v1[1]); w.w = cvt_pk_bf16(v1[2], v1[3]);
-                        *(u32x4*)(rowp + bj * HALF) = w; } }
-        } else if (wc == 0 && fq < 2) {
-#pragma unroll
-            for (int ai = 0; ai < 2; ++ai)
-#pragma unroll
-                for (int m = 0; m < 4; ++m) { float* rowp = ALO + (size_t)(row0 + ai * HALF + m * 16) * 16 + 8 * fq;
-                    *(f32x4*)rowp = acc[ai][0][m][0]; *(f32x4*)(rowp + 4) = acc[ai][0][m][1]; }
+                for (int m = 0; m < 4; ++m) { const int r = row0 + ai * HALF + m * 16; float mu, rs; L.row_stats(r, mu, rs);
+                    f32x4 v[2];
+#pragma unroll
+                    for (int n = 0; n < 2; ++n) v[n] = ((acc[ai][bj][m][n] - k1[n] * mu) * rs + k2[n]) * sc;
+                    if (u.pn < 12) { u32x4 w; w.x = cvt_pk_bf16(v[0][0], v[0][1]); w.y = cvt_pk_bf16(v[0][2], v[0][3]); w.z = cvt_pk_bf16(v[1][0], v[1][1]); w.w = cvt_pk_bf16(v[1][2], v[1][3]);
+                        *(u32x4*)(HQ + (size_t)r * 3072 + col0 + bj * HALF) = w; }
+                    else if (bj == 0 && wc == 0 && fq < 2) { float* rowp = ALO + (size_t)r * 16 + 8 * fq; *(f32x4*)rowp = v[0]; *(f32x4*)(rowp + 4) = v[1]; } }
         }
     }
 };
 struct EpiRgg {
     static constexpr bool PERM = true;
-    bf16_t* HR;
+    bf16_t* HR; LnFold L;
     __device__ __forceinline__ void operator()(const f32x4 (&acc)[2][2][4][2], const Unit& u, int wr, int wc, int fr, int fq) const {
         const int row0 = u.pm * BM + wr * 64 + fr, col0 = u.pn * BM + wc * 32 + 8 * fq; const bool is_r = u.pn < 8;
 #pragma unroll
-        for (int ai = 0; ai < 2; ++ai)
-#pragma unroll
-            for (int m = 0; m < 4; ++m) { bf16_t* rowp = HR + (size_t)(row0 + ai * HALF + m * 16) * 6144 + col0;
-#pragma unroll
-                for (int bj = 0; bj < 2; ++bj) { float o[8];
+        for (int bj = 0; bj < 2; ++bj) {
+            f32x4 k1[2], k2[2];
+#pragma unroll
+            for (int n = 0; n < 2; ++n) { k1[n] = *(const f32x4*)(L.c1 + col0 + bj * HALF + 4 * n); k2[n] = *(const f32x4*)(L.c2 + col0 + bj * HALF + 4 * n); }
+#pragma unroll
+            for (int ai = 0; ai < 2; ++ai)
+#pragma unroll
+                for (int m = 0; m < 4; ++m) { const int r = row0 + ai * HALF + m * 16; float mu, rs; L.row_stats(r, mu, rs);
+                    float o[8];
 #pragma unroll
                     for (int n = 0; n < 2; ++n)
 #pragma unroll
-                        for (int e = 0; e < 4; ++e) { const float x = acc[ai][bj][m][n][e], sg = sigmoidf_(x); o[4 * n + e] = is_r ? x * sg : sg; }
+                        for (int e = 0; e < 4; ++e) { const float x = rs * (acc[ai][bj][m][n][e] - mu * k1[n][e]) + k2[n][e], sg = sigmoidf_(x); o[4 * n + e] = is_r ? x * sg : sg; }
                     u32x4 w; w.x = cvt_pk_bf16(o[0], o[1]); w.y = cvt_pk_bf16(o[2], o[3]); w.z = cvt_pk_bf16(o[4], o[5]); w.w = cvt_pk_bf16(o[6], o[7]);
-                    *(u32x4*)(rowp + bj * HALF) = w; } }
+                    *(u32x4*)(HR + (size_t)r * 6144 + col0 + bj * HALF) = w; }
+        }
     }
 };
 struct EpiPool {
@@ -311,10 +357,15 @@
                  O_NGS = O_NPS + (size_t)2 * DECB * PBUF * PW, O_END = O_NGS + (size_t)2 * DECB * GH * DK * DV;
 
 constexpr size_t MiB = 1u << 20;
-constexpr size_t WS_CTL = 0, CTL_ZERO_BYTES = 1 * MiB;
+constexpr size_t WS_CTL = 0, CTL_ZERO_BYTES = 2 * MiB;
+constexpr size_t WS_STAT = 128 * 1024, SZ_STAT = (size_t)M * 2 * 4;
+constexpr size_t WS_CFI = 576 * 1024, SZ_CFI = (size_t)FF2 * 4;
+constexpr size_t WS_CMIX = WS_CFI + 8 * SZ_CFI, SZ_CMIX = (size_t)(3328 + 6144 + 2048) * 4;
+constexpr size_t WS_ZERO = WS_CMIX + 4 * SZ_CMIX;
+static_assert(WS_STAT + 6 * SZ_STAT <= WS_CFI && WS_ZERO + SZ_CFI <= CTL_ZERO_BYTES, "zeroed region");
 constexpr size_t SZ_WFI = (size_t)FF2 * D * 2, SZ_WFO = (size_t)D * FF * 2, SZ_WUQKA = (size_t)3328 * D * 2, SZ_WV = (size_t)D * D * 2, SZ_WRGG = (size_t)6144 * D * 2,
                  SZ_WPOOL = (size_t)2048 * 256 * 2, SZ_WSQ = (size_t)D * D * 2;
-constexpr size_t WS_WFI = 1 * MiB;
+constexpr size_t WS_WFI = 2 * MiB;
 constexpr size_t WS_WFO = WS_WFI + 4 * SZ_WFI;
 constexpr size_t WS_WUQKA = WS_WFO + 4 * SZ_WFO;
 constexpr size_t WS_WV = WS_WUQKA + 2 * SZ_WUQKA;
@@ -322,9 +373,9 @@
 constexpr size_t WS_WPOOL = WS_WRGG + 2 * SZ_WRGG;
 constexpr size_t WS_WGO = WS_WPOOL + 2 * SZ_WPOOL;
 constexpr size_t WS_WO = WS_WGO + 2 * SZ_WSQ;
-constexpr size_t WS_XF = WS_WO + 2 * SZ_WSQ;
-constexpr size_t WS_XB = WS_XF + (size_t)M * D * 4;
-constexpr size_t WS_Y = WS_XB + (size_t)M * D * 2;
+constexpr size_t WS_XB = WS_WO + 2 * SZ_WSQ;
+constexpr size_t WS_YB = WS_XB + (size_t)M * D * 2;
+constexpr size_t WS_Y = WS_YB + (size_t)M * D * 2;
 constexpr size_t WS_ACT = WS_Y + (size_t)M * D * 4;
 constexpr size_t WS_HQ = WS_ACT + (size_t)M * FF * 2;
 constexpr size_t WS_HR = WS_HQ + (size_t)M * 3072 * 2;
@@ -452,14 +503,30 @@
     return v;
 }
 
-__device__ __forceinline__ void transpose_item(const float* W, int ldw, int k0, int n0, bf16* WT, int ldd, int dst_row0, LAS float* scr, int lane) {
+__device__ __forceinline__ void transpose_item(const float* W, int ldw, int k0, int n0, bf16* WT, int ldd, int dst_row0, LAS float* scr, int lane, const float* g, const float* b, float* c1, float* c2) {
 #pragma unroll 8
     for (int i = 0; i < 32; ++i) { const int kk = 2 * i + (lane >> 5); scr[kk * 33 + (lane & 31)] = W[(size_t)(k0 + kk) * ldw + n0 + (lane & 31)]; }
     LDS_WAIT(); asm volatile("" ::: "memory");
     const int c = lane & 7;
+    float gk[8], bk[8];
+    if (g) {
+#pragma unroll
+        for (int e = 0; e < 8; ++e) { gk[e] = g[k0 + 8 * c + e]; bk[e] = b[k0 + 8 * c + e]; } }
 #pragma unroll
     for (int j = 0; j < 4; ++j) { const int n = (lane >> 3) + 8 * j; const LAS float* s = scr + (8 * c) * 33 + n;
-        v4u o; o.x = pk2(s[0 * 33], s[1 * 33]); o.y = pk2(s[2 * 33], s[3 * 33]); o.z = pk2(s[4 * 33], s[5 * 33]); o.w = pk2(s[6 * 33], s[7 * 33]);
+        float wv[8];
+#pragma unroll
+        for (int e = 0; e < 8; ++e) wv[e] = s[e * 33];
+        v4u o;
+        if (g) {
+            float p2 = 0.f;
+#pragma unroll
+            for (int e = 0; e < 8; ++e) { p2 += bk[e] * wv[e]; wv[e] *= gk[e]; }
+            o.x = pk2(wv[0], wv[1]); o.y = pk2(wv[2], wv[3]); o.z = pk2(wv[4], wv[5]); o.w = pk2(wv[6], wv[7]);
+            float p1 = ((pg8::bf_lo(o.x) + pg8::bf_hi(o.x)) + (pg8::bf_lo(o.y) + pg8::bf_hi(o.y))) + ((pg8::bf_lo(o.z) + pg8::bf_hi(o.z)) + (pg8::bf_lo(o.w) + pg8::bf_hi(o.w)));
+            p1 += __shfl_xor(p1, 1); p1 += __shfl_xor(p1, 2); p1 += __shfl_xor(p1, 4); p2 += __shfl_xor(p2, 1); p2 += __shfl_xor(p2, 2); p2 += __shfl_xor(p2, 4);
+            if (c == 0) { __hip_atomic_fetch_add(c1 + dst_row0 + n, p1, __ATOMIC_RELAXED, __HIP_MEMORY_SCOPE_AGENT); __hip_atomic_fetch_add(c2 + dst_row0 + n, p2, __ATOMIC_RELAXED, __HIP_MEMORY_SCOPE_AGENT); }
+        } else { o.x = pk2(wv[0], wv[1]); o.y = pk2(wv[2], wv[3]); o.z = pk2(wv[4], wv[5]); o.w = pk2(wv[6], wv[7]); }
         *(GAS v4u*)(WT + (size_t)(dst_row0 + n) * ldd + k0 + 8 * c) = o; }
     LDS_WAIT(); asm volatile("" ::: "memory");
 }
@@ -480,34 +547,40 @@
     const int gw = BID * NWAVES + wave_o, NGW = GRID * NWAVES;
     const float* w_ffn_in = TP(const float, 6); const float* w_ffn_out = TP(const float, 7); const float* w_in = TP(const float, 8); const float* pool_w = TP(const float, 9);
     const float* w_gla_out = TP(const float, 14); const float* w_out = TP(const float, 15);
+    const float* ln_g = TP(const float, 4); const float* ln_b = TP(const float, 5);
     for (int it = gw; it < 2 * IT_LAYER; it += NGW) {
         const int l = it / IT_LAYER; int r = it % IT_LAYER;
         if (r < 2 * IT_FI) { const int f = r / IT_FI; r %= IT_FI; const int nblk = FF2 / 32, kb = r / nblk, nb = r % nblk, n0 = 32 * nb, seg = n0 / FF, c = n0 % FF;
-            transpose_item(w_ffn_in + (size_t)(l * 2 + f) * D * FF2, FF2, 64 * kb, n0, (bf16*)(ws + WS_WFI + (size_t)(l * 2 + f) * SZ_WFI), D, 256 * (c / 128) + 128 * seg + (c % 128), scr, lane_o); continue; }
+            const int lnidx = (f == 1) ? (l * 3 + 1) : ((l - 1) * 3 + 2); const bool fold = !(l == 0 && f == 0);
+            float* cc = (float*)(ws + WS_CFI + (size_t)(l * 2 + f) * 2 * SZ_CFI);
+            transpose_item(w_ffn_in + (size_t)(l * 2 + f) * D * FF2, FF2, 64 * kb, n0, (bf16*)(ws + WS_WFI + (size_t)(l * 2 + f) * SZ_WFI), D, 256 * (c / 128) + 128 * seg + (c % 128), scr, lane_o,
+                           fold ? ln_g + (size_t)lnidx * D : nullptr, ln_b + (size_t)(fold ? lnidx : 0) * D, cc, cc + FF2); continue; }
         r -= 2 * IT_FI;
         if (r < 2 * IT_FO) { const int f = r / IT_FO; r %= IT_FO; const int nblk = D / 32, kb = r / nblk, nb = r % nblk;
-            transpose_item(w_ffn_out + (size_t)(l * 2 + f) * FF * D, D, 64 * kb, 32 * nb, (bf16*)(ws + WS_WFO + (size_t)(l * 2 + f) * SZ_WFO), FF, 32 * nb, scr, lane_o); continue; }
+            transpose_item(w_ffn_out + (size_t)(l * 2 + f) * FF * D, D, 64 * kb, 32 * nb, (bf16*)(ws + WS_WFO + (size_t)(l * 2 + f) * SZ_WFO), FF, 32 * nb, scr, lane_o, nullptr, nullptr, nullptr, nullptr); continue; }
         r -= 2 * IT_FO;
         const float* wi = w_in + (size_t)l * D * INW;
+        const float* mg = ln_g + (size_t)(l * 3) * D; const float* mb = ln_b + (size_t)(l * 3) * D;
+        float* cm1 = (float*)(ws + WS_CMIX + (size_t)l * 2 * SZ_CMIX); float* cm2 = cm1 + (3328 + 6144 + 2048);
         if (r < IT_UQK) { const int nblk = 3072 / 32, kb = r / nblk, nb = r % nblk;
-            transpose_item(wi, INW, 64 * kb, 32 * nb, (bf16*)(ws + WS_WUQKA + (size_t)l * SZ_WUQKA), D, 32 * nb, scr, lane_o); continue; }
+            transpose_item(wi, INW, 64 * kb, 32 * nb, (bf16*)(ws + WS_WUQKA + (size_t)l * SZ_WUQKA), D, 32 * nb, scr, lane_o, mg, mb, cm1, cm2); continue; }
         r -= IT_UQK;
-        if (r < IT_ALO) { transpose_item(wi, INW, 64 * r, 5120, (bf16*)(ws + WS_WUQKA + (size_t)l * SZ_WUQKA), D, 3072, scr, lane_o); continue; }
+        if (r < IT_ALO) { transpose_item(wi, INW, 64 * r, 5120, (bf16*)(ws + WS_WUQKA + (size_t)l * SZ_WUQKA), D, 3072, scr, lane_o, mg, mb, cm1, cm2); continue; }
         r -= IT_ALO;
         if (r < IT_V) { const int nblk = 2048 / 32, kb = r / nblk, nb = r % nblk;
-            transpose_item(wi, INW, 64 * kb, 3072 + 32 * nb, (bf16*)(ws + WS_WV + (size_t)l * SZ_WV), D, 32 * nb, scr, lane_o); continue; }
+            transpose_item(wi, INW, 64 * kb, 3072 + 32 * nb, (bf16*)(ws + WS_WV + (size_t)l * SZ_WV), D, 32 * nb, scr, lane_o, mg, mb, cm1 + 3328 + 6144, cm2 + 3328 + 6144); continue; }
         r -= IT_V;
         if (r < IT_RGG) { const int nblk = 6144 / 32, kb = r / nblk, nb = r % nblk;
-            transpose_item(wi, INW, 64 * kb, 5136 + 32 * nb, (bf16*)(ws + WS_WRGG + (size_t)l * SZ_WRGG), D, 32 * nb, scr, lane_o); continue; }
+            transpose_item(wi, INW, 64 * kb, 5136 + 32 * nb, (bf16*)(ws + WS_WRGG + (size_t)l * SZ_WRGG), D, 32 * nb, scr, lane_o, mg, mb, cm1 + 3328, cm2 + 3328); continue; }
         r -= IT_RGG;
         if (r < IT_POOL) { const int g = r / 64, rr = r % 64, kb = rr / 16, nb = rr % 16;
-            transpose_item(pool_w + (size_t)(l * 4 + g) * 256 * 512, 512, 64 * kb, 32 * nb, (bf16*)(ws + WS_WPOOL + (size_t)l * SZ_WPOOL), 256, g * 512 + 32 * nb, scr, lane_o); continue; }
+            transpose_item(pool_w + (size_t)(l * 4 + g) * 256 * 512, 512, 64 * kb, 32 * nb, (bf16*)(ws + WS_WPOOL + (size_t)l * SZ_WPOOL), 256, g * 512 + 32 * nb, scr, lane_o, nullptr, nullptr, nullptr, nullptr); continue; }
         r -= IT_POOL;
         if (r < IT_SQ) { const int nblk = D / 32, kb = r / nblk, nb = r % nblk;
-            transpose_item(w_gla_out + (size_t)l * D * D, D, 64 * kb, 32 * nb, (bf16*)(ws + WS_WGO + (size_t)l * SZ_WSQ), D, 32 * nb, scr, lane_o); continue; }
+            transpose_item(w_gla_out + (size_t)l * D * D, D, 64 * kb, 32 * nb, (bf16*)(ws + WS_WGO + (size_t)l * SZ_WSQ), D, 32 * nb, scr, lane_o, nullptr, nullptr, nullptr, nullptr); continue; }
         r -= IT_SQ;
         { const int nblk = D / 32, kb = r / nblk, nb = r % nblk;
-            transpose_item(w_out + (size_t)l * D * D, D, 64 * kb, 32 * nb, (bf16*)(ws + WS_WO + (size_t)l * SZ_WSQ), D, 32 * nb, scr, lane_o); }
+            transpose_item(w_out + (size_t)l * D * D, D, 64 * kb, 32 * nb, (bf16*)(ws + WS_WO + (size_t)l * SZ_WSQ), D, 32 * nb, scr, lane_o, nullptr, nullptr, nullptr, nullptr); }
     }
     for (int l = 0; l < 2; ++l) { GAS v4u* z = (GAS v4u*)(ws + WS_WUQKA + (size_t)l * SZ_WUQKA + (size_t)3104 * D * 2); const int n16 = (3328 - 3104) * D * 2 / 16;
         for (int i = gw * 64 + lane_o; i < n16; i += NGW * 64) z[i] = (v4u){0u, 0u, 0u, 0u}; }
@@ -836,7 +909,7 @@
     }
 }
 
-constexpr int N_PHASES = 27;
+constexpr int N_PHASES = 22;
 #ifndef REP_P0
 #define REP_P0 1
 #endif
@@ -901,48 +974,51 @@
     for (int l = 0; l < 2; ++l) {
 #pragma unroll 1
         for (int f = 0; f < 2; ++f) {
+            const bool first = (l == 0 && f == 0);
             if (IN(ph)) REPEAT(REP_FFI) { REPBAR();
 #ifndef SKIP_FFI
-                pg8::Gemm g{WSP(const bf16, WS_XB), WSP(const bf16, WS_WFI + (size_t)(l * 2 + f) * SZ_WFI), M, FF2, D, D, D, 31, 0};
+                const int s_in = (f == 0) ? 3 * l - 1 : 3 * l + 1;
+                pg8::Gemm g{first ? WSP(const bf16, WS_XB) : WSP(const bf16, WS_YB), WSP(const bf16, WS_WFI + (size_t)(l * 2 + f) * SZ_WFI), M, FF2, D, D, D, 31, 0};
                 pg8::StaticOrder S; S.init(M, FF2, GRID, BID);
-                pg8::EpiSwiGLU E{WSP(bf16, WS_ACT), FF};
+                pg8::LnFold L{first ? nullptr : WSP(const float, WS_STAT + (size_t)(first ? 0 : s_in) * SZ_STAT),
+                              first ? WSP(const float, WS_ZERO) : WSP(const float, WS_CFI + (size_t)(l * 2 + f) * 2 * SZ_CFI),
+                              first ? WSP(const float, WS_ZERO) : WSP(const float, WS_CFI + (size_t)(l * 2 + f) * 2 * SZ_CFI + SZ_CFI)};
+                pg8::EpiSwiGLU E{WSP(bf16, WS_ACT), FF, L};
                 pg8::gemm_phase<pg8::EpiSwiGLU, pg8::StaticOrder>(LDSB, g, S, E);
 #endif
             } SEAM(ph); ++ph;
             if (IN(ph)) REPEAT(REP_FFO) { REPBAR();
 #ifndef SKIP_FFO
+                const int s_out = (f == 0) ? 3 * l : 3 * l + 2;
                 pg8::Gemm g{WSP(const bf16, WS_ACT), WSP(const bf16, WS_WFO + (size_t)(l * 2 + f) * SZ_WFO), M, D, FF, FF, FF, 31, 0};
                 pg8::StaticOrder S; S.init(M, D, GRID, BID);
-                const bool first = (l == 0 && f == 0);
-                pg8::EpiResid E{WSP(float, WS_Y), first ? TP(const float, 0) : WSP(const float, WS_XF), first ? TP(const float, 1) : WSP(const float, WS_XF) + (size_t)MP * D, MP, ALPHA, 0.5f};
+                pg8::EpiResid E{WSP(float, WS_Y), WSP(bf16, WS_YB), WSP(float, WS_STAT + (size_t)s_out * SZ_STAT), TP(const float, 0), TP(const float, 1), MP,
+                                first ? nullptr : WSP(const float, WS_STAT + (size_t)(first ? 0 : s_out - 1) * SZ_STAT), TP(const float, 4) + (size_t)(first ? 0 : s_out - 1) * D, TP(const float, 5) + (size_t)(first ? 0 : s_out - 1) * D,
+                                ALPHA, 0.5f};
                 pg8::gemm_phase<pg8::EpiResid, pg8::StaticOrder>(LDSB, g, S, E);
-#endif
-            } SEAM(ph); ++ph;
-            if (IN(ph)) REPEAT(REP_LN) { REPBAR();
-#ifndef SKIP_LN
-                const int idx = (f == 0) ? 0 : 2; const bool fin = (l == 1 && f == 1);
-                ln_phase(F, WSP(const float, WS_Y), TP(const float, 4) + (size_t)(l * 3 + idx) * D, TP(const float, 5) + (size_t)(l * 3 + idx) * D, fin ? TP(float, 16) + O_Y : WSP(float, WS_XF), fin ? nullptr : WSP(bf16, WS_XB));
 #endif
             } SEAM(ph); ++ph;
             if (f == 0) {
                 if (IN(ph)) REPEAT(REP_MIXIN) { REPBAR();
+                    const float* st = WSP(const float, WS_STAT + (size_t)(3 * l) * SZ_STAT);
+                    const float* cm1 = WSP(const float, WS_CMIX + (size_t)l * 2 * SZ_CMIX); const float* cm2 = cm1 + (3328 + 6144 + 2048);
 #ifndef SKIP_UQKA
-                    { pg8::Gemm g{WSP(const bf16, WS_XB), WSP(const bf16, WS_WUQKA + (size_t)l * SZ_WUQKA), M, 3328, D, D, D, 31, 0};
+                    { pg8::Gemm g{WSP(const bf16, WS_YB), WSP(const bf16, WS_WUQKA + (size_t)l * SZ_WUQKA), M, 3328, D, D, D, 31, 0};
                       pg8::StaticOrder S; S.init(M, 3328, GRID, BID);
-                      pg8::EpiUqka E{WSP(bf16, WS_HQ), WSP(float, WS_ALO)};
+                      pg8::EpiUqka E{WSP(bf16, WS_HQ), WSP(float, WS_ALO), pg8::LnFold{st, cm1, cm2}};
                       pg8::gemm_phase<pg8::EpiUqka, pg8::StaticOrder>(LDSB, g, S, E); }
 #endif
 #ifndef SKIP_RGG
-                    { pg8::Gemm g{WSP(const bf16, WS_XB), WSP(const bf16, WS_WRGG + (size_t)l * SZ_WRGG), M, 6144, D, D, D, 31, 0};
+                    { pg8::Gemm g{WSP(const bf16, WS_YB), WSP(const bf16, WS_WRGG + (size_t)l * SZ_WRGG), M, 6144, D, D, D, 31, 0};
                       pg8::StaticOrder S; S.init(M, 6144, GRID, (BID + GRID - 208) % GRID);
-                      pg8::EpiRgg E{WSP(bf16, WS_HR)};
+                      pg8::EpiRgg E{WSP(bf16, WS_HR), pg8::LnFold{st, cm1 + 3328, cm2 + 3328}};
                       pg8::gemm_phase<pg8::EpiRgg, pg8::StaticOrder>(LDSB, g, S, E); }
 #endif
 #ifndef SKIP_VT
-                    { pg8::Gemm g{WSP(const bf16, WS_WV + (size_t)l * SZ_WV), WSP(const bf16, WS_XB), D, M, D, D, D, 31, 0};
+                    { pg8::Gemm g{WSP(const bf16, WS_WV + (size_t)l * SZ_WV), WSP(const bf16, WS_YB), D, M, D, D, D, 31, 0};
                       pg8::StaticOrder S; S.init(D, M, GRID, (BID + GRID - 48) % GRID);
-                      pg8::EpiBf16 E{WSP(bf16, WS_VT), M};
-                      pg8::gemm_phase<pg8::EpiBf16, pg8::StaticOrder>(LDSB, g, S, E); }
+                      pg8::EpiVT E{WSP(bf16, WS_VT), M, pg8::LnFold{st, cm1 + 3328 + 6144, cm2 + 3328 + 6144}};
+                      pg8::gemm_phase<pg8::EpiVT, pg8::StaticOrder>(LDSB, g, S, E); }
 #endif
                 } SEAM(ph); ++ph;
 #ifndef SKIP_PRE
@@ -991,17 +1067,18 @@
 #ifndef SKIP_WO
                     pg8::Gemm g{WSP(const bf16, WS_MG), WSP(const bf16, WS_WO + (size_t)l * SZ_WSQ), M, D, D, D, D, 31, 0};
                     pg8::StaticOrder S; S.init(M, D, GRID, BID);
-                    pg8::EpiResid E{WSP(float, WS_Y), WSP(const float, WS_XF), WSP(const float, WS_XF) + (size_t)MP * D, MP, ALPHA, 1.0f};
+                    pg8::EpiResid E{WSP(float, WS_Y), WSP(bf16, WS_YB), WSP(float, WS_STAT + (size_t)(3 * l + 1) * SZ_STAT), TP(const float, 0), TP(const float, 1), MP,
+                                    WSP(const float, WS_STAT + (size_t)(3 * l) * SZ_STAT), TP(const float, 4) + (size_t)(3 * l) * D, TP(const float, 5) + (size_t)(3 * l) * D, ALPHA, 1.0f};
                     pg8::gemm_phase<pg8::EpiResid, pg8::StaticOrder>(LDSB, g, S, E);
 #endif
                 } SEAM(ph); ++ph;
-#ifndef SKIP_LN2
-                if (IN(ph)) { ln_phase(F, WSP(const float, WS_Y), TP(const float, 4) + (size_t)(l * 3 + 1) * D, TP(const float, 5) + (size_t)(l * 3 + 1) * D, WSP(float, WS_XF), WSP(bf16, WS_XB)); }
-#endif
-                SEAM(ph); ++ph;
             }
         }
     }
+#ifndef SKIP_LN
+    if (IN(ph)) REPEAT(REP_LN) { REPBAR(); ln_phase(F, WSP(const float, WS_Y), TP(const float, 4) + (size_t)5 * D, TP(const float, 5) + (size_t)5 * D, TP(float, 16) + O_Y, nullptr); }
+#endif
+    ++ph;
 #undef IN
 #undef SEAM
 }
```

New measurement: 5.026 ms. 2.0% less time.
